# Kernel tuning notes

Hardware: AMD Instinct MI355X
Metric: run time of the kernel (lower is better)

The kernel has to match this reference:

```python
import math
import jax, jax.numpy as jnp
from jax import lax

D_MODEL = 2048
BATCH = 2
SEQ = 4096
DEPTH = 2

GRID_W = 64
CTX_LEN = 256
D_FF = 5504
N_MOD = 9
CHUNK = 128
A_WIDTH = 1024
A_GROUPS = 8
A_GROUP_DIM = A_WIDTH // A_GROUPS
B_WIDTH = 1024
B_HEAD_DIM = 64
B_HEADS = B_WIDTH // B_HEAD_DIM
DECAY_LORA = 96
ICL_LORA = 96
GATE_LORA = 256
C_HEADS = 8
C_HEAD_DIM = 64
C_WIDTH = C_HEADS * 2 * C_HEAD_DIM
BRANCH_W = 1024
N_BRANCH = 3
PROJ_SIZES = (A_WIDTH, A_WIDTH, 3 * B_WIDTH, GATE_LORA, 2 * DECAY_LORA, 2 * ICL_LORA, 3 * C_WIDTH, N_BRANCH * D_MODEL)
PROJ_W = sum(PROJ_SIZES)
ROPE_BASE = 10000.0
ROPE_AXIS_DIM = C_HEAD_DIM // 2
Q_BLOCK = 128
NORM_EPS = 1e-6
LN_X_EPS = 64e-5


def rms_norm(x, g, eps=NORM_EPS):
    x32 = x.astype(jnp.float32)
    y = x32 * lax.rsqrt(jnp.mean(x32 * x32, axis=-1, keepdims=True) + eps)
    return (y * g.astype(jnp.float32)).astype(x.dtype)


def modulate(h, shift, scale):
    return h * (1 + scale) + shift


def swiglu(h, w_in, w_out):
    gate, up = jnp.split(h @ w_in, 2, axis=-1)
    return (jax.nn.silu(gate) * up) @ w_out


def split_proj(p):
    out, start = [], 0
    for n in PROJ_SIZES:
        out.append(p[..., start:start + n])
        start += n
    return out


def conv3_centered(x, w):
    xp = jnp.pad(x, ((0, 0), (1, 1), (0, 0)))
    return xp[:, :-2] * w[0] + xp[:, 1:-1] * w[1] + xp[:, 2:] * w[2]


def rope_tables(n_tokens, dtype):
    rows = n_tokens // GRID_W
    row = jnp.repeat(jnp.arange(rows), GRID_W).astype(jnp.float32)
    col = jnp.tile(jnp.arange(GRID_W), rows).astype(jnp.float32)
    inv = 1.0 / (ROPE_BASE ** (jnp.arange(0, ROPE_AXIS_DIM, 2, dtype=jnp.float32) / ROPE_AXIS_DIM))
    ar, ac = row[:, None] * inv, col[:, None] * inv
    return tuple(t[:, None, None, :].astype(dtype) for t in (jnp.cos(ar), jnp.sin(ar), jnp.cos(ac), jnp.sin(ac)))


def _rotate(x, cos, sin):
    x1, x2 = jnp.split(x, 2, axis=-1)
    return jnp.concatenate([x1 * cos - x2 * sin, x2 * cos + x1 * sin], axis=-1)


def rope_2d(x, tabs):
    cr, sr, cc, sc = tabs
    return jnp.concatenate([_rotate(x[..., :ROPE_AXIS_DIM], cr, sr), _rotate(x[..., ROPE_AXIS_DIM:], cc, sc)], axis=-1)


def gmlp_branch(pu, pv, v_norm, ws, bs):
    bn, t, _ = pu.shape
    u = jax.nn.gelu(pu)
    v = rms_norm(jax.nn.gelu(pv).reshape(bn, t, A_GROUPS, A_GROUP_DIM), v_norm.reshape(A_GROUPS, A_GROUP_DIM))
    v = v.reshape(bn, t // CHUNK, CHUNK, A_GROUPS, A_GROUP_DIM)
    sv = jnp.einsum('gpq,bnqgc->bnpgc', ws, v) + bs.T[:, :, None]
    return u * sv.reshape(bn, t, A_WIDTH)


def rwkv_prep(p_rkv, p_w, p_a, conv_w, w0, w_up, a0, a_up, k_k, k_a):
    r, k, v = jnp.split(conv3_centered(p_rkv, conv_w), 3, axis=-1)
    bn, t, _ = r.shape
    f32 = jnp.float32
    heads = lambda z: z.astype(f32).reshape(z.shape[:-1] + (B_HEADS, B_HEAD_DIM))
    w_lo = w0 + jnp.einsum('btdr,drc->btdc', jnp.tanh(p_w.reshape(bn, t, 2, DECAY_LORA)), w_up)
    decay = jnp.exp(-jnp.exp(-jax.nn.softplus(-w_lo.astype(f32)) - 0.5))
    a = jax.nn.sigmoid((a0 + jnp.einsum('btdr,drc->btdc', p_a.reshape(bn, t, 2, ICL_LORA), a_up)).astype(f32))
    kk = heads(k * k_k)
    kk = kk * lax.rsqrt(jnp.sum(kk * kk, axis=-1, keepdims=True) + 1e-12)
    k_dir = k.astype(f32)[:, :, None, :] * (1 + (a - 1) * k_a.astype(f32))
    return (heads(r), heads(k_dir), heads(v), kk, heads(decay), heads(a))


def wkv7_scan(s0, decay, k, v, kk, a, r, reverse):
    seqs = (decay, k, v, kk, kk * a) + ((r,) if r is not None else ())
    xs = tuple(jnp.moveaxis(z, 1, 0) for z in seqs)

    def step(s, inp):
        w_t, k_t, v_t, kk_t, b_t = inp[:5]
        sa = jnp.einsum('bhvk,bhk->bhv', s, kk_t)
        s = s * w_t[:, :, None, :] - sa[..., None] * b_t[:, :, None, :] + v_t[..., None] * k_t[:, :, None, :]
        if r is None:
            return s, None
        return s, jnp.einsum('bhvk,bhk->bhv', s, inp[5])

    s, ys = lax.scan(step, s0, xs, reverse=reverse)
    return s, (None if r is None else jnp.moveaxis(ys, 0, 1))


def rwkv_bidirectional(prep_l, prep_c, ctx_out):
    r_l, kd_l, v_l, kk_l, dec_l, a_l = prep_l
    r_c, kd_c, v_c, kk_c, dec_c, a_c = prep_c
    s0 = jnp.zeros((r_l.shape[0], B_HEADS, B_HEAD_DIM, B_HEAD_DIM), jnp.float32)
    o_l, o_c = None, None
    for d in (0, 1):
        rev = d == 1
        s_c, yc_d = wkv7_scan(s0, dec_c[:, :, d], kd_c[:, :, d], v_c, kk_c, a_c[:, :, d], r_c if ctx_out else None, rev)
        _, yl_d = wkv7_scan(s_c, dec_l[:, :, d], kd_l[:, :, d], v_l, kk_l, a_l[:, :, d], r_l, rev)
        o_l = yl_d if o_l is None else o_l + yl_d
        if ctx_out:
            o_c = yc_d if o_c is None else o_c + yc_d
    return o_l, o_c


def rwkv_out(y, prep, p_g, g_up, ln_g, ln_b, r_k, out_dtype):
    r, k_dir, v = prep[0], prep[1], prep[2]
    mu = jnp.mean(y, axis=-1, keepdims=True)
    var = jnp.mean(jnp.square(y - mu), axis=-1, keepdims=True)
    y = (y - mu) * lax.rsqrt(var + LN_X_EPS) * ln_g.reshape(B_HEADS, B_HEAD_DIM) + ln_b.reshape(B_HEADS, B_HEAD_DIM)
    k_bar = 0.5 * (k_dir[:, :, 0] + k_dir[:, :, 1])
    y = y + jnp.sum(r * k_bar * r_k, axis=-1, keepdims=True) * v
    g = jax.nn.sigmoid(p_g) @ g_up
    bn, t = y.shape[:2]
    return y.reshape(bn, t, B_WIDTH).astype(out_dtype) * g


def diff_heads(p):
    q, k, v = jnp.split(p, 3, axis=-1)
    bn, t, _ = p.shape
    return (q.reshape(bn, t, C_HEADS, 2, C_HEAD_DIM), k.reshape(bn, t, C_HEADS, 2, C_HEAD_DIM),
            v.reshape(bn, t, C_HEADS, 2 * C_HEAD_DIM))


def diff_attn(q, k, v, lam):
    s = jnp.einsum('bqhjd,bkhjd->bhjqk', q, k).astype(jnp.float32) * (C_HEAD_DIM ** -0.5)
    p = jax.nn.softmax(s, axis=-1)
    attn = p[:, :, 0] - lam * p[:, :, 1]
    return jnp.einsum('bhqk,bkhe->bqhe', attn.astype(v.dtype), v)


def diff_post(o, subln, lam_init):
    return (rms_norm(o, subln) * (1.0 - lam_init)).reshape(o.shape[0], o.shape[1], C_WIDTH)


def gated_merge(ys, p_gate, b_gate, w_branch, w_out):
    gates = jnp.split(p_gate, N_BRANCH, axis=-1)
    z = jax.nn.sigmoid(gates[0] + b_gate[0]) * (ys[0] @ w_branch[0])
    for i in range(1, N_BRANCH):
        z = z + jax.nn.sigmoid(gates[i] + b_gate[i]) * (ys[i] @ w_branch[i])
    return z @ w_out


def token_mixer(h, hc, lp, lam_init, tabs, ctx_out):
    pl = split_proj(h @ lp['w_in'])
    pc = split_proj(hc @ lp['w_in'])
    ya = gmlp_branch(pl[0], pl[1], lp['gm_v_norm'], lp['gm_ws'], lp['gm_bs'])
    rw_args = (lp['rw_conv'], lp['rw_w0'], lp['rw_w_up'], lp['rw_a0'], lp['rw_a_up'], lp['rw_k_k'], lp['rw_k_a'])
    prep_l = rwkv_prep(pl[2], pl[4], pl[5], *rw_args)
    prep_c = rwkv_prep(pc[2], pc[4], pc[5], *rw_args)
    o_l, o_c = rwkv_bidirectional(prep_l, prep_c, ctx_out)
    out_args = (lp['rw_g_up'], lp['rw_ln_g'], lp['rw_ln_b'], lp['rw_r_k'])
    yb = rwkv_out(o_l, prep_l, pl[3], *out_args, h.dtype)
    lam_v = lp['da_lam'].astype(jnp.float32)
    lam = jnp.exp(jnp.sum(lam_v[0] * lam_v[1])) - jnp.exp(jnp.sum(lam_v[2] * lam_v[3])) + lam_init
    ql, kl, vl = diff_heads(pl[6])
    ql = rope_2d(rms_norm(ql, lp['da_q_norm']), tabs)
    kl = rope_2d(rms_norm(kl, lp['da_k_norm']), tabs)
    qc_raw, kc_raw, vc = diff_heads(pc[6])
    kc = rms_norm(kc_raw, lp['da_k_norm'])
    k_all = jnp.concatenate([kl, kc], axis=1)
    v_all = jnp.concatenate([vl, vc], axis=1)
    bn, t = h.shape[0], h.shape[1]
    nb = t // Q_BLOCK
    qb = jnp.moveaxis(ql.reshape(bn, nb, Q_BLOCK, C_HEADS, 2, C_HEAD_DIM), 1, 0)
    ob = lax.map(lambda qq: diff_attn(qq, k_all, v_all, lam), qb)
    o = jnp.moveaxis(ob, 0, 1).reshape(bn, t, C_HEADS, 2 * C_HEAD_DIM)
    yc = diff_post(o, lp['da_subln'], lam_init)
    y = gated_merge([ya, yb, yc], pl[7], lp['b_gate'], lp['w_branch'], lp['w_out'])
    if not ctx_out:
        return y, None
    ya_c = gmlp_branch(pc[0], pc[1], lp['gm_v_norm'], lp['gm_ws'], lp['gm_bs'])
    yb_c = rwkv_out(o_c, prep_c, pc[3], *out_args, hc.dtype)
    qc = rms_norm(qc_raw, lp['da_q_norm'])
    yc_c = diff_post(diff_attn(qc, kc, vc, lam), lp['da_subln'], lam_init)
    y_ctx = gated_merge([ya_c, yb_c, yc_c], pc[7], lp['b_gate'], lp['w_branch'], lp['w_out'])
    return y, y_ctx


def layer_forward(x, xc, mod, modc, lp, lam_init, tabs, last):
    ada = lambda m, j: m[..., j:j + 1, :]

    def half_ffn(z, m, i, w):
        hn = modulate(rms_norm(z, lp['norm_g'][i]), ada(m, 3 * i), ada(m, 3 * i + 1))
        return z + 0.5 * ada(m, 3 * i + 2) * swiglu(hn, lp['ffn_w_in'][w], lp['ffn_w_out'][w])

    x = half_ffn(x, mod, 0, 0)
    xc = half_ffn(xc, modc, 0, 0)
    h = modulate(rms_norm(x, lp['norm_g'][1]), ada(mod, 3), ada(mod, 4))
    hc = modulate(rms_norm(xc, lp['norm_g'][1]), ada(modc, 3), ada(modc, 4))
    y, yc = token_mixer(h, hc, lp, lam_init, tabs, ctx_out=not last)
    x = x + ada(mod, 5) * y
    x = half_ffn(x, mod, 2, 1)
    if not last:
        xc = xc + ada(modc, 5) * yc
        xc = half_ffn(xc, modc, 2, 1)
    return x, xc


def setup_inputs(seed: int = 0) -> dict:
    key = jax.random.key(seed)
    ks = jax.random.split(key, 32)
    nrm = lambda k, shape, s: jax.random.normal(k, shape, jnp.float32) * s
    L = DEPTH
    return {
        'x': nrm(ks[0], (BATCH, SEQ, D_MODEL), 1.0),
        'c': nrm(ks[1], (BATCH, D_MODEL), 1.0),
        'ctx': nrm(ks[2], (BATCH, CTX_LEN, D_MODEL), 1.0),
        'c_ctx': nrm(ks[3], (D_MODEL,), 1.0),
        'w_ada': nrm(ks[4], (L, D_MODEL, N_MOD * D_MODEL), 0.5 * D_MODEL ** -0.5),
        'b_ada': nrm(ks[5], (L, N_MOD * D_MODEL), 0.02),
        'norm_g': 1.0 + nrm(ks[6], (L, 3, D_MODEL), 0.02),
        'ffn_w_in': nrm(ks[7], (L, 2, D_MODEL, 2 * D_FF), D_MODEL ** -0.5),
        'ffn_w_out': nrm(ks[8], (L, 2, D_FF, D_MODEL), D_FF ** -0.5),
        'w_in': nrm(ks[9], (L, D_MODEL, PROJ_W), D_MODEL ** -0.5),
        'gm_v_norm': 1.0 + nrm(ks[10], (L, A_WIDTH), 0.02),
        'gm_ws': nrm(ks[11], (L, A_GROUPS, CHUNK, CHUNK), CHUNK ** -0.5),
        'gm_bs': 1.0 + nrm(ks[12], (L, A_GROUPS, CHUNK), 0.02),
        'rw_conv': nrm(ks[13], (L, 3, 3 * B_WIDTH), 0.3).at[:, 1].add(1.0),
        'rw_w0': nrm(ks[14], (L, 2, B_WIDTH), 0.5),
        'rw_w_up': nrm(ks[15], (L, 2, DECAY_LORA, B_WIDTH), DECAY_LORA ** -0.5),
        'rw_a0': nrm(ks[16], (L, 2, B_WIDTH), 0.5),
        'rw_a_up': nrm(ks[17], (L, 2, ICL_LORA, B_WIDTH), ICL_LORA ** -0.5),
        'rw_g_up': nrm(ks[18], (L, GATE_LORA, B_WIDTH), GATE_LORA ** -0.5),
        'rw_k_k': 1.0 + nrm(ks[19], (L, B_WIDTH), 0.1),
        'rw_k_a': 1.0 + nrm(ks[20], (L, B_WIDTH), 0.1),
        'rw_r_k': nrm(ks[21], (L, B_HEADS, B_HEAD_DIM), 0.1),
        'rw_ln_g': 1.0 + nrm(ks[22], (L, B_WIDTH), 0.02),
        'rw_ln_b': nrm(ks[23], (L, B_WIDTH), 0.02),
        'da_q_norm': 1.0 + nrm(ks[24], (L, C_HEAD_DIM), 0.02),
        'da_k_norm': 1.0 + nrm(ks[25], (L, C_HEAD_DIM), 0.02),
        'da_lam': nrm(ks[26], (L, 4, C_HEAD_DIM), 0.1),
        'da_subln': 1.0 + nrm(ks[27], (L, 2 * C_HEAD_DIM), 0.02),
        'w_branch': nrm(ks[28], (L, N_BRANCH, BRANCH_W, D_MODEL), BRANCH_W ** -0.5),
        'b_gate': nrm(ks[29], (L, N_BRANCH, D_MODEL), 0.02),
        'w_out': nrm(ks[30], (L, D_MODEL, D_MODEL), D_MODEL ** -0.5),
    }


def reference(x, c, ctx, c_ctx, w_ada, b_ada, norm_g, ffn_w_in, ffn_w_out, w_in, gm_v_norm, gm_ws, gm_bs,
              rw_conv, rw_w0, rw_w_up, rw_a0, rw_a_up, rw_g_up, rw_k_k, rw_k_a, rw_r_k, rw_ln_g, rw_ln_b,
              da_q_norm, da_k_norm, da_lam, da_subln, w_branch, b_gate, w_out):
    tabs = rope_tables(x.shape[1], x.dtype)
    xc = ctx
    for l in range(DEPTH):
        lp = dict(norm_g=norm_g[l], ffn_w_in=ffn_w_in[l], ffn_w_out=ffn_w_out[l], w_in=w_in[l],
                  gm_v_norm=gm_v_norm[l], gm_ws=gm_ws[l], gm_bs=gm_bs[l], rw_conv=rw_conv[l],
                  rw_w0=rw_w0[l], rw_w_up=rw_w_up[l], rw_a0=rw_a0[l], rw_a_up=rw_a_up[l], rw_g_up=rw_g_up[l],
                  rw_k_k=rw_k_k[l], rw_k_a=rw_k_a[l], rw_r_k=rw_r_k[l], rw_ln_g=rw_ln_g[l], rw_ln_b=rw_ln_b[l],
                  da_q_norm=da_q_norm[l], da_k_norm=da_k_norm[l], da_lam=da_lam[l], da_subln=da_subln[l],
                  w_branch=w_branch[l], b_gate=b_gate[l], w_out=w_out[l])
        mod = (jax.nn.silu(c) @ w_ada[l] + b_ada[l]).reshape(c.shape[0], N_MOD, D_MODEL)
        modc = (jax.nn.silu(c_ctx) @ w_ada[l] + b_ada[l]).reshape(N_MOD, D_MODEL)
        lam_init = 0.8 - 0.6 * math.exp(-0.3 * l)
        x, xc = layer_forward(x, xc, mod, modc, lp, lam_init, tabs, last=(l == DEPTH - 1))
    return x
```

## Files before the change

### kernel.hip

```cpp
#include <hip/hip_runtime.h>
#include <cstdio>
#include <cstdint>
namespace pg8 {
#define PG8_LAS __attribute__((address_space(3)))
typedef unsigned short bf16_t;
typedef short bf16x8 __attribute__((ext_vector_type(8)));
typedef float f32x4 __attribute__((ext_vector_type(4)));
typedef unsigned u32x4 __attribute__((ext_vector_type(4)));
constexpr int BM = 256, BK = 64, HALF = 128, HTB = HALF * BK * 2  , STAGE_BYTES = 8 * HTB, NXCD = 8, WGM = 8;

__host__ __device__ __forceinline__ int lds_byte(int r, int c) { const int st = (r >> 4) * 2 + (c >> 5), rr = r & 15, cc = c & 31, ob = rr * 64 + cc * 2; return st * 1024 + (ob ^ (((ob >> 9) & 1) << 5)); }
__host__ __device__ __forceinline__ void stage_rc(int b, int& R, int& C) { const int st = b / 1024, sb = b % 1024, swz = sb ^ (((sb >> 9) & 1) << 5); R = (st >> 1) * 16 + swz / 64; C = (st & 1) * 32 + (swz % 64) / 2; }
__host__ __device__ __forceinline__ int perm32(int rho) { const int n = rho >> 4, i = rho & 15; return 8 * (i >> 2) + 4 * n + (i & 3); }

struct Unit { int pm, pn, ks, kn, aux; };
struct Gemm { const bf16_t* A; const bf16_t* Bt; int M, N, K; };

struct StaticOrder {
    int nM, nN, nwg, G, c;
    __host__ __device__ void init(int M, int N, int G_, int c_) { nM = M / BM; nN = N / BM; nwg = nM * nN; G = G_; c = c_; }
    __host__ __device__ bool next(int i, Unit& u) const {
        const long L = (long)i * G + c; if (L >= nwg) return false;
        int wgid = (int)L; { const int q = nwg / NXCD, r = nwg % NXCD, xcd = wgid % NXCD, off = wgid / NXCD; wgid = (xcd < r ? xcd * (q + 1) : r * (q + 1) + (xcd - r) * q) + off; }
        const int nig = WGM * nN, gid = wgid / nig, fm = gid * WGM, gsz = (nM - fm) < WGM ? (nM - fm) : WGM;
        u.pm = fm + ((wgid % nig) % gsz); u.pn = (wgid % nig) / gsz; u.ks = 0; u.kn = 0; u.aux = 0; return true;
    }
    __device__ __forceinline__ void a_ready(const Unit&) const {}
    __device__ __forceinline__ void done(const Unit&) const {}
};

__device__ __forceinline__ unsigned cvt_pk_bf16(float lo, float hi) { unsigned r; asm volatile("v_cvt_pk_bf16_f32 %0, %1, %2" : "=v"(r) : "v"(lo), "v"(hi)); return r; }
typedef float f32x2 __attribute__((ext_vector_type(2)));
typedef unsigned u32x2 __attribute__((ext_vector_type(2)));
__device__ __forceinline__ float fsigmoid(float x) { return __builtin_amdgcn_rcpf(1.f + __expf(-x)); }
__device__ __forceinline__ float bflo(unsigned w) { return __builtin_bit_cast(float, w << 16); }
__device__ __forceinline__ float bfhi(unsigned w) { return __builtin_bit_cast(float, w & 0xffff0000u); }

struct EpiSwiglu {
    static constexpr bool PERM = true, AFTER_DRAIN = false;
    bf16_t* H; int ldh;
    __device__ __forceinline__ void operator()(const f32x4 (&acc)[2][2][4][2], const Unit& u, int wr, int wc, int fr, int fq) const {
        const int col0 = u.pn * HALF + wc * 32 + 8 * fq, row0 = u.pm * BM + wr * 64 + fr;
#pragma unroll
        for (int ai = 0; ai < 2; ++ai)
#pragma unroll
            for (int m = 0; m < 4; ++m) {
                const f32x4 g0 = acc[ai][0][m][0], g1 = acc[ai][0][m][1], u0 = acc[ai][1][m][0], u1 = acc[ai][1][m][1];
                float o[8];
#pragma unroll
                for (int e = 0; e < 4; ++e) { o[e] = g0[e] * fsigmoid(g0[e]) * u0[e]; o[4 + e] = g1[e] * fsigmoid(g1[e]) * u1[e]; }
                u32x4 w; w.x = cvt_pk_bf16(o[0], o[1]); w.y = cvt_pk_bf16(o[2], o[3]); w.z = cvt_pk_bf16(o[4], o[5]); w.w = cvt_pk_bf16(o[6], o[7]);
                *(u32x4*)(H + (size_t)(row0 + ai * HALF + m * 16) * ldh + col0) = w;
            }
    }
};

struct EpiResid {
    static constexpr bool PERM = true, AFTER_DRAIN = false;
    const float* xin; long din; float* out; long dout; const float* gvec; int gstride; float scale; int nlat_tiles, tiles_per_set; bf16_t* part; int nctx_rows;
    __device__ __forceinline__ void operator()(const f32x4 (&acc)[2][2][4][2], const Unit& u, int wr, int wc, int fr, int fq) const {
        const bool isctx = u.pm >= nlat_tiles;
        const int set = isctx ? 2 : (u.pm / tiles_per_set);
        const float* gv = gvec + (size_t)set * gstride;
        const int colb = u.pn * BM + wc * 32 + 8 * fq;
        const long rbase = (long)(u.pm * BM + wr * 64 + fr) * 2048 + colb;
        const float* xi = xin + rbase + (isctx ? din : 0L); float* xo = out + rbase + (isctx ? dout : 0L);
        f32x4 gg[2][2];
#pragma unroll
        for (int bj = 0; bj < 2; ++bj)
#pragma unroll
            for (int n = 0; n < 2; ++n) gg[bj][n] = *(const f32x4*)(gv + colb + bj * HALF + 4 * n) * scale;
        if (u.kn != 0) {
            bf16_t* pp = part + ((size_t)u.aux * (size_t)nctx_rows + (size_t)((u.pm - nlat_tiles) * BM + wr * 64 + fr)) * 2048 + colb;
#pragma unroll
            for (int ai = 0; ai < 2; ++ai)
#pragma unroll
                for (int m = 0; m < 4; ++m)
#pragma unroll
                    for (int bj = 0; bj < 2; ++bj) { const f32x4 v0 = gg[bj][0] * acc[ai][bj][m][0], v1 = gg[bj][1] * acc[ai][bj][m][1];
                        u32x4 w; w.x = cvt_pk_bf16(v0[0], v0[1]); w.y = cvt_pk_bf16(v0[2], v0[3]); w.z = cvt_pk_bf16(v1[0], v1[1]); w.w = cvt_pk_bf16(v1[2], v1[3]);
                        *(u32x4*)(pp + (size_t)(ai * HALF + m * 16) * 2048 + bj * HALF) = w; }
            return;
        }
#pragma unroll
        for (int ai = 0; ai < 2; ++ai) {
            f32x4 xv[4][2][2];
#pragma unroll
            for (int m = 0; m < 4; ++m)
#pragma unroll
                for (int bj = 0; bj < 2; ++bj)
#pragma unroll
                    for (int n = 0; n < 2; ++n) xv[m][bj][n] = *(const f32x4*)(xi + (size_t)(ai * HALF + m * 16) * 2048 + bj * HALF + 4 * n);
#pragma unroll
            for (int m = 0; m < 4; ++m)
#pragma unroll
                for (int bj = 0; bj < 2; ++bj)
#pragma unroll
                    for (int n = 0; n < 2; ++n) *(f32x4*)(xo + (size_t)(ai * HALF + m * 16) * 2048 + bj * HALF + 4 * n) = xv[m][bj][n] + gg[bj][n] * acc[ai][bj][m][n];
        }
    }
};
struct SplitCtxOrder {
    int G, c, nlat_tiles, nctx_tiles, nsplit, ntk;
    __device__ __forceinline__ bool next(int i, Unit& u) const {
        const int e = i * G + c, nl = nlat_tiles * 8;
        if (e < nl) { u.pm = e >> 3; u.pn = e & 7; u.ks = 0; u.kn = 0; u.aux = 0; return true; }
        const int f = e - nl; if (f >= nctx_tiles * 8 * nsplit) return false;
        const int sp = f % nsplit, t = f / nsplit, np = ntk >> 1, p0 = sp * np / nsplit, p1 = (sp + 1) * np / nsplit;
        u.pm = nlat_tiles + (t >> 3); u.pn = t & 7; u.ks = 2 * p0; u.kn = 2 * (p1 - p0); u.aux = sp; return true;
    }
    __device__ __forceinline__ void a_ready(const Unit&) const {}
    __device__ __forceinline__ void done(const Unit&) const {}
};
struct ProjOrder : StaticOrder {
    int skip_ctx;
    __device__ __forceinline__ bool next(int i, Unit& u) const {
        if (StaticOrder::next(i, u)) return true;
        if (!skip_ctx) return false;
        const long L = (long)i * G + c - nwg; if (L >= 2 * 23) return false;
        const int x = (int)L % 23; u.pm = nM + (int)L / 23; u.pn = x < 15 ? 8 + x : 27 + (x - 15); u.ks = 0; u.kn = 0; u.aux = 0; return true;
    }
};
struct LoraOrder : StaticOrder {
    __device__ __forceinline__ bool next(int i, Unit& u) const {
        if (!StaticOrder::next(i, u)) return false;
        const int sec = u.pn >> 2; int k4 = 4; asm volatile("" : "+s"(k4));
        u.ks = sec == 0 ? 0 : (sec <= 2 ? 4 : 8); u.kn = k4; return true;
    }
};

__device__ __forceinline__ float ftanh_e(float x) { return 1.f - 2.f * __builtin_amdgcn_rcpf(__expf(2.f * x) + 1.f); }
__device__ __forceinline__ float gelu_e(float x) { return 0.5f * x * (1.f + ftanh_e(0.7978845608f * (x + 0.044715f * x * x * x))); }
struct EpiProj {
    static constexpr bool PERM = true, AFTER_DRAIN = false;
    bf16_t* P; int ldp; bf16_t* ACT; bf16_t* QK; const float* qn; const float* kn; const float* rope; int nlat_rows, tseq;
    __device__ __forceinline__ void operator()(const f32x4 (&acc)[2][2][4][2], const Unit& u, int wr, int wc, int fr, int fq) const {
        const int pn = u.pn, row0 = u.pm * BM + wr * 64 + fr;
        if (pn >= 23 && pn <= 30) {
            const bool isq = pn <= 26; const int gi = (pn - 23) * 4 + wc;
            const float* gain = isq ? qn : kn;
            f32x4 gg[2][2];
#pragma unroll
            for (int bj = 0; bj < 2; ++bj)
#pragma unroll
                for (int n = 0; n < 2; ++n) gg[bj][n] = *(const f32x4*)(gain + bj * 32 + n * 16 + 4 * fq);
            const float qs = isq ? 0.18033688011112042f : 1.f;
#pragma unroll
            for (int ai = 0; ai < 2; ++ai)
#pragma unroll
                for (int m = 0; m < 4; ++m) {
                    const int row = row0 + ai * HALF + m * 16;
                    f32x4 x[2][2]; float ss = 0.f;
#pragma unroll
                    for (int bj = 0; bj < 2; ++bj)
#pragma unroll
                        for (int n = 0; n < 2; ++n) { x[bj][n] = acc[ai][bj][m][n]; ss += (x[bj][n][0] * x[bj][n][0] + x[bj][n][1] * x[bj][n][1]) + (x[bj][n][2] * x[bj][n][2] + x[bj][n][3] * x[bj][n][3]); }
                    ss += __shfl_xor(ss, 16); ss += __shfl_xor(ss, 32);
                    const float rinv = __builtin_amdgcn_rsqf(ss * (1.f / 64.f) + 1e-6f);
#pragma unroll
                    for (int bj = 0; bj < 2; ++bj)
#pragma unroll
                        for (int n = 0; n < 2; ++n) x[bj][n] = x[bj][n] * rinv * gg[bj][n];
                    if (row < nlat_rows) { const int t = row & (tseq - 1);
#pragma unroll
                        for (int bj = 0; bj < 2; ++bj) { const int p = bj == 0 ? (t >> 6) : (t & 63);
                            const f32x4 cs0 = *(const f32x4*)(rope + (p * 16 + 4 * fq) * 2), cs1 = *(const f32x4*)(rope + (p * 16 + 4 * fq) * 2 + 4);
                            const f32x4 c = {cs0[0], cs0[2], cs1[0], cs1[2]}, s = {cs0[1], cs0[3], cs1[1], cs1[3]};
                            const f32x4 a = x[bj][0], b2 = x[bj][1];
                            x[bj][0] = a * c - b2 * s; x[bj][1] = b2 * c + a * s; } }
                    bf16_t* dst = QK + (size_t)row * 2048 + gi * 64 + 8 * fq;
#pragma unroll
                    for (int bj = 0; bj < 2; ++bj) { const f32x4 v0 = x[bj][0] * qs, v1 = x[bj][1] * qs;
                        u32x4 w; w.x = cvt_pk_bf16(v0[0], v0[1]); w.y = cvt_pk_bf16(v0[2], v0[3]); w.z = cvt_pk_bf16(v1[0], v1[1]); w.w = cvt_pk_bf16(v1[2], v1[3]);
                        *(u32x4*)(dst + bj * 32) = w; }
                }
            return;
        }
        if (pn >= 20 && pn <= 22) {
#pragma unroll
            for (int bj = 0; bj < 2; ++bj) {
                const int cc = bj * HALF + wc * 32 + 8 * fq;
                int dcol, fn;
                if (pn == 20) { dcol = cc; fn = 1; }
                else if (pn == 21) { if (cc < 96) { dcol = 256 + cc; fn = 2; } else if (cc < 192) { dcol = 384 + (cc - 96); fn = 2; } else { dcol = 512 + (cc - 192); fn = 0; } }
                else { if (cc < 32) { dcol = 576 + cc; fn = 0; } else if (cc < 128) { dcol = 640 + (cc - 32); fn = 0; } else { dcol = -1; fn = 0; } }
                if (dcol < 0) continue;
#pragma unroll
                for (int ai = 0; ai < 2; ++ai)
#pragma unroll
                    for (int m = 0; m < 4; ++m) {
                        f32x4 v0 = acc[ai][bj][m][0], v1 = acc[ai][bj][m][1];
                        if (fn != 0) {
#pragma unroll
                            for (int e = 0; e < 4; ++e) { v0[e] = fn == 1 ? fsigmoid(v0[e]) : ftanh_e(v0[e]); v1[e] = fn == 1 ? fsigmoid(v1[e]) : ftanh_e(v1[e]); } }
                        u32x4 w; w.x = cvt_pk_bf16(v0[0], v0[1]); w.y = cvt_pk_bf16(v0[2], v0[3]); w.z = cvt_pk_bf16(v1[0], v1[1]); w.w = cvt_pk_bf16(v1[2], v1[3]);
                        *(u32x4*)(ACT + (size_t)(row0 + ai * HALF + m * 16) * 768 + dcol) = w;
                    }
            }
            return;
        }
        const bool dogelu = pn < 8;
        const int col0 = pn * BM + wc * 32 + 8 * fq;
#pragma unroll
        for (int ai = 0; ai < 2; ++ai)
#pragma unroll
            for (int m = 0; m < 4; ++m) {
                bf16_t* rowp = P + (size_t)(row0 + ai * HALF + m * 16) * ldp + col0;
#pragma unroll
                for (int bj = 0; bj < 2; ++bj) {
                    f32x4 v0 = acc[ai][bj][m][0], v1 = acc[ai][bj][m][1];
                    if (dogelu) {
#pragma unroll
                        for (int e = 0; e < 4; ++e) { v0[e] = gelu_e(v0[e]); v1[e] = gelu_e(v1[e]); } }
                    u32x4 w; w.x = cvt_pk_bf16(v0[0], v0[1]); w.y = cvt_pk_bf16(v0[2], v0[3]); w.z = cvt_pk_bf16(v1[0], v1[1]); w.w = cvt_pk_bf16(v1[2], v1[3]);
                    *(u32x4*)(rowp + bj * HALF) = w;
                }
            }
    }
};

struct EpiLora {
    static constexpr bool PERM = true, AFTER_DRAIN = false;
    bf16_t* LO; const float* w0; const float* a0;
    __device__ __forceinline__ void operator()(const f32x4 (&acc)[2][2][4][2], const Unit& u, int wr, int wc, int fr, int fq) const {
        const int sec = u.pn >> 2;
        const int col0 = u.pn * BM + wc * 32 + 8 * fq, row0 = u.pm * BM + wr * 64 + fr, c0 = col0 - sec * 1024;
        const float* bp = (sec <= 2 ? w0 + (sec <= 1 ? 0 : 1024) : a0 + (sec - 3) * 1024) + c0;
#pragma unroll
        for (int ai = 0; ai < 2; ++ai)
#pragma unroll
            for (int m = 0; m < 4; ++m) {
                bf16_t* rowp = LO + (size_t)(row0 + ai * HALF + m * 16) * 5120 + col0;
#pragma unroll
                for (int bj = 0; bj < 2; ++bj) {
                    f32x4 v[2];
#pragma unroll
                    for (int n = 0; n < 2; ++n) { v[n] = acc[ai][bj][m][n];
                        if (sec >= 1) { v[n] = v[n] + *(const f32x4*)(bp + bj * HALF + 4 * n);
#pragma unroll
                            for (int e = 0; e < 4; ++e) { const float s = fsigmoid(v[n][e]); v[n][e] = (sec <= 2) ? 0.8750356f * s : s; } } }
                    u32x4 w; w.x = cvt_pk_bf16(v[0][0], v[0][1]); w.y = cvt_pk_bf16(v[0][2], v[0][3]); w.z = cvt_pk_bf16(v[1][0], v[1][1]); w.w = cvt_pk_bf16(v[1][2], v[1][3]);
                    *(u32x4*)(rowp + bj * HALF) = w;
                }
                asm volatile("" ::: "memory");
            }
    }
};

struct EpiMerge {
    static constexpr bool PERM = true, AFTER_DRAIN = false;
    const bf16_t* pgate; int ldp;
    const float* bgate;
    bf16_t* ZF; bf16_t* Z; int mtiles;
    __device__ __forceinline__ void operator()(const f32x4 (&acc)[2][2][4][2], const Unit& u, int wr, int wc, int fr, int fq) const {
        const int br = u.pn >> 3, pn = u.pn & 7, pm = u.pm - mtiles * br;
        const int col0 = pn * BM + wc * 32 + 8 * fq, row0 = pm * BM + wr * 64 + fr;
        f32x4 bb[2][2];
#pragma unroll
        for (int bj = 0; bj < 2; ++bj)
#pragma unroll
            for (int n = 0; n < 2; ++n) bb[bj][n] = *(const f32x4*)(bgate + br * 2048 + col0 + bj * HALF + 4 * n);
        bf16_t* dstb = br == 2 ? Z : ZF;
#pragma unroll
        for (int ai = 0; ai < 2; ++ai) {
            u32x4 pg[4][2], zf[4][2];
#pragma unroll
            for (int m = 0; m < 4; ++m)
#pragma unroll
                for (int bj = 0; bj < 2; ++bj) { const size_t row = (size_t)(row0 + ai * HALF + m * 16);
                    pg[m][bj] = *(const u32x4*)(pgate + row * ldp + br * 2048 + col0 + bj * HALF);
                    if (br >= 1) zf[m][bj] = *(const u32x4*)(ZF + row * 2048 + col0 + bj * HALF); }
#pragma unroll
            for (int m = 0; m < 4; ++m)
#pragma unroll
                for (int bj = 0; bj < 2; ++bj) { const size_t row = (size_t)(row0 + ai * HALF + m * 16); const u32x4 q = pg[m][bj];
                    f32x4 g0, g1;
                    g0[0] = bflo(q.x); g0[1] = bfhi(q.x); g0[2] = bflo(q.y); g0[3] = bfhi(q.y); g1[0] = bflo(q.z); g1[1] = bfhi(q.z); g1[2] = bflo(q.w); g1[3] = bfhi(q.w);
                    g0 = g0 + bb[bj][0]; g1 = g1 + bb[bj][1];
                    f32x4 v0, v1;
#pragma unroll
                    for (int e = 0; e < 4; ++e) { v0[e] = fsigmoid(g0[e]) * acc[ai][bj][m][0][e]; v1[e] = fsigmoid(g1[e]) * acc[ai][bj][m][1][e]; }
                    if (br >= 1) { const u32x4 z = zf[m][bj];
                        v0[0] += bflo(z.x); v0[1] += bfhi(z.x); v0[2] += bflo(z.y); v0[3] += bfhi(z.y); v1[0] += bflo(z.z); v1[1] += bfhi(z.z); v1[2] += bflo(z.w); v1[3] += bfhi(z.w); }
                    u32x4 w; w.x = cvt_pk_bf16(v0[0], v0[1]); w.y = cvt_pk_bf16(v0[2], v0[3]); w.z = cvt_pk_bf16(v1[0], v1[1]); w.w = cvt_pk_bf16(v1[2], v1[3]);
                    *(u32x4*)(dstb + row * 2048 + col0 + bj * HALF) = w; }
        }
    }
};
struct MergeOrder {
    int G, c, mtiles, mactive;
    __device__ __forceinline__ bool next(int i, Unit& u) const {
        const int t = (i / 3) * G + c, br = i % 3; if (t >= mactive * 8) return false;
        u.pm = (t >> 3) + mtiles * br; u.pn = (t & 7) + 8 * br; u.ks = 0; u.kn = 0; u.aux = 0; return true;
    }
    __device__ __forceinline__ void a_ready(const Unit&) const {}
    __device__ __forceinline__ void done(const Unit&) const {}
};

template <class Epi, class Sched, bool ALIGN_EPI = false, bool SP2 = false>
__device__ __forceinline__ void gemm_phase(PG8_LAS unsigned char* lds, const Gemm g, const Sched& S, const Epi& E) {
    const int tid = threadIdx.x, wid = __builtin_amdgcn_readfirstlane(tid >> 6), lane = tid & 63, wr = wid >> 2, wc = wid & 3, fr = lane & 15, fq = lane >> 4;
    const int K = g.K, nt = K / BK;
    unsigned voffA[2], voffB[2];
#pragma unroll
    for (int i = 0; i < 2; ++i) { int R, C; stage_rc(tid * 16 + i * 8192, R, C); const int Rb = Epi::PERM ? ((R & ~31) + perm32(R & 31)) : R;
        voffA[i] = (unsigned)(R * K + C) * 2u; voffB[i] = (unsigned)(Rb * K + C) * 2u; }
    const size_t kstep = (size_t)(BK * 2);
    const size_t hstep = (size_t)HALF * K * 2;
    const size_t tstep = 2 * hstep;
    const unsigned ldsw = (unsigned)wid * 1024u;
    const int aoff = lds_byte(wr * 64 + fr, fq * 8), boff = lds_byte(wc * 32 + fr, fq * 8);
#define PG8_SA(b, h) (((b) * 2 + (h)) * HTB)
#define PG8_SB(b, h) ((4 + (b) * 2 + (h)) * HTB)
#define PG8_STAGE(bufoff, gbase, voff) do { _Pragma("unroll") for (int _i = 0; _i < 2; ++_i) \
        __builtin_amdgcn_global_load_lds((const unsigned*)((const char*)(gbase) + (voff)[_i]), (PG8_LAS unsigned*)(lds + (bufoff) + ldsw + _i * 8192), 16, 0, 0); } while (0)
#define PG8_LDA(dst, b, h) do { _Pragma("unroll") for (int m = 0; m < 4; ++m) _Pragma("unroll") for (int k = 0; k < 2; ++k) dst[m][k] = *(const PG8_LAS bf16x8*)(lds + PG8_SA(b, h) + aoff + m * 2048 + k * 1024); } while (0)
#define PG8_LDB(dst, b, h) do { _Pragma("unroll") for (int n = 0; n < 2; ++n) _Pragma("unroll") for (int k = 0; k < 2; ++k) dst[n][k] = *(const PG8_LAS bf16x8*)(lds + PG8_SB(b, h) + boff + n * 2048 + k * 1024); } while (0)
#define PG8_MMA(ai, bj, At, Bt) do { __builtin_amdgcn_s_setprio(1); _Pragma("unroll") for (int m = 0; m < 4; ++m) _Pragma("unroll") for (int n = 0; n < 2; ++n) _Pragma("unroll") for (int k = 0; k < 2; ++k) \
        acc[ai][bj][m][n] = __builtin_amdgcn_mfma_f32_16x16x32_bf16(Bt[n][k], At[m][k], acc[ai][bj][m][n], 0, 0, 0); __builtin_amdgcn_s_setprio(0); } while (0)
#define PG8_WAIT_V(n) asm volatile("s_waitcnt vmcnt(" #n ")" ::: "memory")
#define PG8_WAIT_L(n) asm volatile("s_waitcnt lgkmcnt(" #n ")" ::: "memory")
#define PG8_BAR __builtin_amdgcn_s_barrier()
#define PG8_SCHED __builtin_amdgcn_sched_barrier(0)
    Unit cur, nxt; int ui = 0;
    if (!S.next(0, cur)) return;
    f32x4 acc[2][2][4][2];
#pragma unroll
    for (int a = 0; a < 2; ++a)
#pragma unroll
        for (int b = 0; b < 2; ++b)
#pragma unroll
            for (int m = 0; m < 4; ++m)
#pragma unroll
                for (int n = 0; n < 2; ++n) acc[a][b][m][n] = (f32x4){0.f, 0.f, 0.f, 0.f};
    bf16x8 At[4][2], B0[2][2], B1[2][2];
    const char* cA = (const char*)g.A + (size_t)cur.pm * tstep + (size_t)cur.ks * kstep; const char* cB = (const char*)g.Bt + (size_t)cur.pn * tstep + (size_t)cur.ks * kstep;
    int ntc = cur.kn ? cur.kn : nt;
    S.a_ready(cur);
    if constexpr (SP2) {
        PG8_STAGE(PG8_SB(0, 0), cB, voffB); PG8_STAGE(PG8_SB(0, 1), cB + hstep, voffB); PG8_STAGE(PG8_SA(0, 0), cA, voffA); PG8_STAGE(PG8_SA(0, 1), cA + hstep, voffA);
        if (wr == 1) PG8_BAR;
        PG8_WAIT_V(2); PG8_BAR;
        PG8_STAGE(PG8_SB(1, 0), cB + kstep, voffB); PG8_STAGE(PG8_SA(1, 0), cA + kstep, voffA); PG8_STAGE(PG8_SB(1, 1), cB + hstep + kstep, voffB);
        PG8_WAIT_V(6); PG8_BAR;
    } else {
        PG8_STAGE(PG8_SB(0, 0), cB, voffB); PG8_STAGE(PG8_SA(0, 0), cA, voffA); PG8_STAGE(PG8_SB(0, 1), cB + hstep, voffB); PG8_STAGE(PG8_SA(0, 1), cA + hstep, voffA);
        if (wr == 1) PG8_BAR;
        PG8_WAIT_V(4); PG8_BAR;
        PG8_STAGE(PG8_SB(1, 0), cB + kstep, voffB); PG8_STAGE(PG8_SA(1, 0), cA + kstep, voffA); PG8_STAGE(PG8_SB(1, 1), cB + hstep + kstep, voffB);
        PG8_WAIT_V(6); PG8_BAR;
    }
    for (;;) {
        const bool has_next = S.next(ui + 1, nxt);
        const char* nA = has_next ? (const char*)g.A + (size_t)nxt.pm * tstep + (size_t)nxt.ks * kstep : cA; const char* nB = has_next ? (const char*)g.Bt + (size_t)nxt.pn * tstep + (size_t)nxt.ks * kstep : cB;
        for (int t = 0; t < ntc; t += 2) {
            const bool last = (t == ntc - 2);
            const char* a1 = cA + (size_t)(t + 1) * kstep;
            const char* a2 = last ? nA : cA + (size_t)(t + 2) * kstep; const char* b2 = last ? nB : cB + (size_t)(t + 2) * kstep;
            const char* a3 = a2 + kstep; const char* b3 = b2 + kstep;
            if (last && has_next) S.a_ready(nxt);
            if constexpr (SP2) {
            PG8_LDB(B0, 0, 0); PG8_LDB(B1, 0, 1); PG8_SCHED; PG8_LDA(At, 0, 0); PG8_STAGE(PG8_SA(1, 1), a1 + hstep, voffA);
            PG8_WAIT_V(8); PG8_WAIT_L(0); PG8_BAR; PG8_MMA(0, 0, At, B0); PG8_MMA(0, 1, At, B1); PG8_BAR; PG8_SCHED;
            PG8_LDA(At, 0, 1); PG8_STAGE(PG8_SB(0, 0), b2, voffB); PG8_STAGE(PG8_SB(0, 1), b2 + hstep, voffB); PG8_STAGE(PG8_SA(0, 0), a2, voffA);
            PG8_WAIT_V(8); PG8_WAIT_L(0); PG8_BAR; PG8_MMA(1, 0, At, B0); PG8_MMA(1, 1, At, B1); PG8_BAR; PG8_SCHED;
            PG8_LDB(B0, 1, 0); PG8_LDB(B1, 1, 1); PG8_SCHED; PG8_LDA(At, 1, 0); PG8_STAGE(PG8_SA(0, 1), a2 + hstep, voffA);
            PG8_WAIT_V(8); PG8_WAIT_L(0); PG8_BAR; PG8_MMA(0, 0, At, B0); PG8_MMA(0, 1, At, B1); PG8_BAR; PG8_SCHED;
            PG8_LDA(At, 1, 1); PG8_STAGE(PG8_SB(1, 0), b3, voffB); PG8_STAGE(PG8_SB(1, 1), b3 + hstep, voffB); PG8_STAGE(PG8_SA(1, 0), a3, voffA);
            PG8_WAIT_V(8); PG8_WAIT_L(0); PG8_BAR; PG8_MMA(1, 0, At, B0); PG8_MMA(1, 1, At, B1); PG8_BAR; PG8_SCHED;
            } else {
            PG8_LDB(B0, 0, 0); PG8_SCHED; PG8_LDA(At, 0, 0); PG8_STAGE(PG8_SA(1, 1), a1 + hstep, voffA);
            PG8_WAIT_L(8); PG8_BAR; PG8_WAIT_L(0); PG8_MMA(0, 0, At, B0); PG8_BAR; PG8_SCHED;
            PG8_LDB(B1, 0, 1); PG8_STAGE(PG8_SB(0, 0), b2, voffB);
            PG8_BAR; PG8_WAIT_L(0); PG8_MMA(0, 1, At, B1); PG8_BAR;
            PG8_LDA(At, 0, 1); PG8_STAGE(PG8_SA(0, 0), a2, voffA);
            PG8_BAR; PG8_WAIT_L(0); PG8_MMA(1, 0, At, B0); PG8_BAR; PG8_SCHED;
            PG8_STAGE(PG8_SB(0, 1), b2 + hstep, voffB);
            PG8_WAIT_V(6); PG8_BAR; PG8_MMA(1, 1, At, B1); PG8_BAR;
            PG8_LDB(B0, 1, 0); PG8_SCHED; PG8_LDA(At, 1, 0); PG8_STAGE(PG8_SA(0, 1), a2 + hstep, voffA);
            PG8_WAIT_L(8); PG8_BAR; PG8_WAIT_L(0); PG8_MMA(0, 0, At, B0); PG8_BAR; PG8_SCHED;
            PG8_LDB(B1, 1, 1); PG8_STAGE(PG8_SB(1, 0), b3, voffB);
            PG8_BAR; PG8_WAIT_L(0); PG8_MMA(0, 1, At, B1); PG8_BAR;
            PG8_LDA(At, 1, 1); PG8_STAGE(PG8_SA(1, 0), a3, voffA);
            PG8_BAR; PG8_WAIT_L(0); PG8_MMA(1, 0, At, B0); PG8_BAR; PG8_SCHED;
            PG8_STAGE(PG8_SB(1, 1), b3 + hstep, voffB);
            PG8_WAIT_V(6); PG8_BAR; PG8_MMA(1, 1, At, B1); PG8_BAR;
            }
        }
        if constexpr (ALIGN_EPI) { if (wr == 0) PG8_BAR; }
        if constexpr (!Epi::AFTER_DRAIN) { E(acc, cur, wr, wc, fr, fq); S.done(cur); }
        if (!has_next) break;
#pragma unroll
        for (int a = 0; a < 2; ++a)
#pragma unroll
            for (int b = 0; b < 2; ++b)
#pragma unroll
                for (int m = 0; m < 4; ++m)
#pragma unroll
                    for (int n = 0; n < 2; ++n) acc[a][b][m][n] = (f32x4){0.f, 0.f, 0.f, 0.f};
        cur = nxt; cA = nA; cB = nB; ++ui; ntc = cur.kn ? cur.kn : nt;
        if constexpr (ALIGN_EPI) { if (wr == 1) PG8_BAR; }
    }
    PG8_WAIT_V(0);
    if constexpr (!ALIGN_EPI) { if (wr == 0) PG8_BAR; }
    PG8_BAR;
    if constexpr (Epi::AFTER_DRAIN) { E.fused(acc, cur, wr, wc, fr, fq, lds, wid, lane); S.done(cur); }
#undef PG8_SA
#undef PG8_SB
#undef PG8_STAGE
#undef PG8_LDA
#undef PG8_LDB
#undef PG8_MMA
#undef PG8_WAIT_V
#undef PG8_WAIT_L
#undef PG8_BAR
#undef PG8_SCHED
}
}

constexpr int NWAVES = 8, NTHR = NWAVES * 64;
constexpr int DM = 2048, FF = 5504, FF2 = 2 * FF, NLAT = 8192, NCTX = 512, MT = NLAT + NCTX, TSEQ = 4096, TCTX = 256;
constexpr int PROJ = 14976, PROJP = 15104;
constexpr int P_U = 0, P_V = 1024, P_RKV = 2048, P_G = 5120, P_W = 5376, P_A = 5568, P_QKV = 5760, P_GATE = 8832;
constexpr int P_V2 = 31 * 256, P_GATE2 = 35 * 256;
constexpr int ACTW = 768, LOW = 5120;
constexpr int NLAYER = 2, NMOD = 9;

constexpr size_t MiB = 1u << 20;
constexpr size_t al(size_t x) { return (x + MiB - 1) / MiB * MiB; }
constexpr size_t WS_CTL = 0, CTL_ZERO_BYTES = 1 * MiB;
constexpr size_t WS_MODS = 1 * MiB;
constexpr size_t WS_ROPE = WS_MODS + al((size_t)NLAYER * 3 * NMOD * DM * 4);
constexpr size_t WS_WF1 = WS_ROPE + MiB;
constexpr size_t SZ_WF1 = (size_t)FF2 * DM * 2;
constexpr size_t WS_WF2 = WS_WF1 + al(4 * SZ_WF1);
constexpr size_t SZ_WF2 = (size_t)DM * FF * 2;
constexpr size_t WS_WIN = WS_WF2 + al(4 * SZ_WF2);
constexpr size_t SZ_WIN = (size_t)PROJP * DM * 2;
constexpr size_t WS_WLO = WS_WIN + al(2 * SZ_WIN);
constexpr size_t SZ_WLO = (size_t)LOW * ACTW * 2;
constexpr size_t WS_WBR = WS_WLO + al(2 * SZ_WLO);
constexpr size_t SZ_WBR = (size_t)3 * DM * 1024 * 2;
constexpr size_t WS_WOUT = WS_WBR + al(2 * SZ_WBR);
constexpr size_t SZ_WOUT = (size_t)DM * DM * 2;
constexpr size_t WS_XS = WS_WOUT + al(2 * SZ_WOUT);
constexpr size_t WS_XN = WS_XS + al((size_t)MT * DM * 4);
constexpr size_t WS_P = WS_XN + al((size_t)MT * DM * 2);
constexpr size_t WS_R1 = WS_P + al((size_t)MT * PROJP * 2);
constexpr size_t WS_ACT = WS_R1 + al((size_t)MT * FF * 2);
constexpr size_t WS_RKVK = WS_ACT + al((size_t)MT * ACTW * 2);
constexpr size_t WS_QK = WS_RKVK + al((size_t)MT * 4096 * 2);
constexpr size_t WS_YS = WS_QK + al((size_t)MT * DM * 2);
constexpr size_t WS_Y3 = WS_YS + al((size_t)2 * MT * 1024 * 2);
constexpr size_t WS_OJ = WS_Y3 + al((size_t)3 * MT * 1024 * 2);
constexpr size_t WS_PART = WS_OJ + al((size_t)2 * MT * 1024 * 2);
constexpr size_t WS_ZF = WS_PART + al((size_t)16 * NCTX * DM * 2);
constexpr size_t WS_IMG = WS_ZF + al((size_t)MT * DM * 2);
constexpr size_t WS_END = WS_IMG + al((size_t)64 * 136 * 22528);

constexpr int CW_TMO = 0, CW_CODE = 1, CW_BAR = 4096;

constexpr int RING_BYTES = 131072, LDSCTL_OFF = RING_BYTES, MISC_OFF = LDSCTL_OFF + 320, LDS_BYTES = 147456;

#define GAS __attribute__((address_space(1)))
#define LAS __attribute__((address_space(3)))
typedef unsigned short bf16;
typedef unsigned v4u __attribute__((ext_vector_type(4)));
typedef unsigned v2u __attribute__((ext_vector_type(2)));
typedef float f32x4 __attribute__((ext_vector_type(4)));
typedef short bf16x8 __attribute__((ext_vector_type(8)));
typedef GAS unsigned gu32;
#define RLX_AGENT __ATOMIC_RELAXED, __HIP_MEMORY_SCOPE_AGENT
__device__ __forceinline__ unsigned f2bf(float f) { unsigned u = __builtin_bit_cast(unsigned, f); return (u + 0x7fffu + ((u >> 16) & 1u)) >> 16; }
__device__ __forceinline__ unsigned pk2(float lo, float hi) { return f2bf(lo) | (f2bf(hi) << 16); }
__device__ __forceinline__ float bflo(unsigned w) { return __builtin_bit_cast(float, w << 16); }
__device__ __forceinline__ float bfhi(unsigned w) { return __builtin_bit_cast(float, w & 0xffff0000u); }
__device__ __forceinline__ float bf1(bf16 h) { return __builtin_bit_cast(float, (unsigned)h << 16); }
__device__ __forceinline__ void unpack8(const v4u w, float (&f)[8]) { f[0] = bflo(w.x); f[1] = bfhi(w.x); f[2] = bflo(w.y); f[3] = bfhi(w.y); f[4] = bflo(w.z); f[5] = bfhi(w.z); f[6] = bflo(w.w); f[7] = bfhi(w.w); }
__device__ __forceinline__ v4u pack8(const float (&f)[8]) { v4u w; w.x = pk2(f[0], f[1]); w.y = pk2(f[2], f[3]); w.z = pk2(f[4], f[5]); w.w = pk2(f[6], f[7]); return w; }
__device__ __forceinline__ float fsigm(float x) { return __builtin_amdgcn_rcpf(1.f + __expf(-x)); }
__device__ __forceinline__ float ftanh(float x) { return 1.f - 2.f * __builtin_amdgcn_rcpf(__expf(2.f * x) + 1.f); }
__device__ __forceinline__ float gelu_t(float x) { return 0.5f * x * (1.f + ftanh(0.7978845608f * (x + 0.044715f * x * x * x))); }
__device__ __forceinline__ float wave_sum(float v) {
#pragma unroll
    for (int o = 1; o < 64; o <<= 1) v += __shfl_xor(v, o);
    return v;
}
#define XB_TMO      128
#define XB_XCNT(j)  (256  + 64 * (j))
#define XB_XSUB(j)  (1280 + 64 * (j))
#define XB_XGEN(j)  (2304 + 64 * (j))
#define XB_TOP      3328
#define XB_TOPGEN   3392
#define XCD_BAR_WORDS 3456
#define XB_SPIN_CAP (1u << 18)

__device__ __forceinline__ unsigned xb_ld(unsigned* p)              { return __hip_atomic_load(p, __ATOMIC_RELAXED, __HIP_MEMORY_SCOPE_AGENT); }
__device__ __forceinline__ unsigned xb_add(unsigned* p, unsigned v) { return __hip_atomic_fetch_add(p, v, __ATOMIC_RELAXED, __HIP_MEMORY_SCOPE_AGENT); }
__device__ __forceinline__ unsigned xb_xcc_id() { return (unsigned)__builtin_amdgcn_s_getreg((3 << 11) | 20) & 0xFu; }
#define XB_SPIN(cond, bar) do { unsigned _sp = 0; while (cond) { __builtin_amdgcn_s_sleep(1); \
    if ((++_sp & 255u) == 0u) { if (xb_ld(&(bar)[XB_TMO])) break; if (_sp > XB_SPIN_CAP) { atomicAdd(&(bar)[XB_TMO], 1u); break; } } } } while (0)

struct XcdBarrier {
    unsigned* bar; unsigned x;
    volatile LAS unsigned* st;
};

__device__ __forceinline__ XcdBarrier xcd_barrier_post(unsigned* bar, volatile LAS unsigned* st) {
    XcdBarrier b; b.bar = bar; b.x = xb_xcc_id(); b.st = st;
    if (threadIdx.x == 0) (void)xb_add(&bar[XB_XCNT(b.x)], 1u);
    return b;
}
__device__ __forceinline__ void xcd_barrier_complete(unsigned* bar, unsigned x, unsigned& nloc, unsigned& nx) {
    const unsigned G = gridDim.x * gridDim.y * gridDim.z;
    unsigned sum, cnt, mine, sp = 0u;
    for (;;) {
        sum = 0u; cnt = 0u; mine = 0u;
#pragma unroll
        for (unsigned j = 0; j < 16; ++j) { const unsigned c = xb_ld(&bar[XB_XCNT(j)]); sum += c; cnt += (c > 0u) ? 1u : 0u; mine = (j == x) ? c : mine; }
        if (sum == G) break;
        __builtin_amdgcn_s_sleep(1);
        if ((++sp & 255u) == 0u) { if (xb_ld(&bar[XB_TMO])) break; if (sp > XB_SPIN_CAP) { atomicAdd(&bar[XB_TMO], 1u); break; } }
    }
    nloc = mine > 0u ? mine : 1u; nx = cnt > 0u ? cnt : 1u;
}

__device__ __forceinline__ void xcd_barrier(const XcdBarrier& b) {
    asm volatile("s_waitcnt vmcnt(0)" ::: "memory");
    __syncthreads();
    if (threadIdx.x == 0) {
        unsigned* bar = b.bar;
        __builtin_amdgcn_s_waitcnt(0);
        unsigned nloc = b.st[0], nx = b.st[1];
        if (nloc == 0u) { xcd_barrier_complete(bar, b.x, nloc, nx); b.st[0] = nloc; b.st[1] = nx; }
        const unsigned old = xb_add(&bar[XB_XSUB(b.x)], 1u);
        const unsigned gen = old / nloc;
        if (old + 1u == (gen + 1u) * nloc) {
            __builtin_amdgcn_fence(__ATOMIC_RELEASE, "agent");
            asm volatile("s_waitcnt vmcnt(0)" ::: "memory");
            const unsigned og = xb_add(&bar[XB_TOP], 1u);
            const unsigned tg = og / nx;
            if (og + 1u == (tg + 1u) * nx) xb_add(&bar[XB_TOPGEN], 1u);
            else XB_SPIN(xb_ld(&bar[XB_TOPGEN]) == tg, bar);
            __builtin_amdgcn_fence(__ATOMIC_ACQUIRE, "agent");
            xb_add(&bar[XB_XGEN(b.x)], 1u);
            asm volatile("s_waitcnt vmcnt(0)" ::: "memory");
        } else {
            XB_SPIN(xb_ld(&bar[XB_XGEN(b.x)]) == gen, bar);
            __builtin_amdgcn_fence(__ATOMIC_ACQUIRE, "agent");
            asm volatile("s_waitcnt vmcnt(0)" ::: "memory");
        }
    }
    __syncthreads();
}

struct Args { const float* in[31]; float* out; unsigned char* ws; int ph_lo, ph_hi; };
enum In { I_X = 0, I_C, I_CTX, I_CCTX, I_WADA, I_BADA, I_NORMG, I_FFNIN, I_FFNOUT, I_WIN, I_GMVN, I_GMWS, I_GMBS, I_CONV, I_W0, I_WUP, I_A0, I_AUP, I_GUP, I_KK, I_KA, I_RK, I_LNG, I_LNB,
          I_QN, I_KN, I_LAM, I_SUBLN, I_WBR, I_BGATE, I_WOUT };

__device__ __forceinline__ void ph_ada(const Args& a, int l, LAS unsigned char* lds, int tid, int vcu, int G) {
    LAS float* sc = (LAS float*)lds;
    LAS float* red = sc + 3 * 2048;
    const float* c = a.in[I_C]; const float* cc = a.in[I_CCTX];
    for (int i = tid; i < 3 * 2048; i += NTHR) { const float x = i < 4096 ? c[i] : cc[i - 4096]; sc[i] = x * fsigm(x); }
    __syncthreads();
    const int lane = tid & 63, wave = tid >> 6;
    float* mods = (float*)(a.ws + WS_MODS);
    for (int u = vcu; u < 288; u += G) {
        const int jc = u, j = jc * 64 + lane;
        const float* W = a.in[I_WADA] + (size_t)l * 2048 * 18432 + j;
        float s0 = 0.f, s1 = 0.f, s2 = 0.f;
        const int k0 = wave * 256;
#pragma unroll 16
        for (int k = 0; k < 256; ++k) { const float w = W[(size_t)(k0 + k) * 18432]; s0 += sc[k0 + k] * w; s1 += sc[2048 + k0 + k] * w; s2 += sc[4096 + k0 + k] * w; }
        red[(wave * 3 + 0) * 64 + lane] = s0; red[(wave * 3 + 1) * 64 + lane] = s1; red[(wave * 3 + 2) * 64 + lane] = s2;
        __syncthreads();
        if (wave < 3) { float s = a.in[I_BADA][(size_t)l * 18432 + j];
#pragma unroll
            for (int w8 = 0; w8 < 8; ++w8) s += red[(w8 * 3 + wave) * 64 + lane];
            mods[(size_t)(l * 3 + wave) * 18432 + j] = s; }
        __syncthreads();
    }
}
__device__ __forceinline__ void transpose_item(const float* W, int N, int sc0, bf16* WT, int Kd, int nd0, int k0, LAS float* scr, int lane, bool permq = false) {
    if (sc0 >= 0) {
#pragma unroll
        for (int i = 0; i < 32; ++i) { const int kk = 2 * i + (lane >> 5); scr[kk * 33 + (lane & 31)] = W[(size_t)(k0 + kk) * N + sc0 + (lane & 31)]; }
    } else {
#pragma unroll 8
        for (int i = 0; i < 32; ++i) { const int kk = 2 * i + (lane >> 5); scr[kk * 33 + (lane & 31)] = 0.f; }
    }
    asm volatile("s_waitcnt lgkmcnt(0)" ::: "memory");
    const int c = lane & 7;
#pragma unroll
    for (int j = 0; j < 4; ++j) { const int n = (lane >> 3) + 8 * j;
        const int ns = permq ? (((n & 7) < 4) ? 4 * (n >> 3) + (n & 7) : 16 + 4 * (n >> 3) + (n & 7) - 4) : n;
        const LAS float* s = scr + (8 * c) * 33 + ns;
        v4u o; o.x = pk2(s[0 * 33], s[1 * 33]); o.y = pk2(s[2 * 33], s[3 * 33]); o.z = pk2(s[4 * 33], s[5 * 33]); o.w = pk2(s[6 * 33], s[7 * 33]);
        *(GAS v4u*)(WT + (size_t)(nd0 + n) * Kd + k0 + 8 * c) = o; }
    asm volatile("s_waitcnt lgkmcnt(0)" ::: "memory");
}
__device__ __forceinline__ void ph_weights(const Args& a, int l, LAS unsigned char* lds, int tid, int vcu, int G) {
    const int lane = tid & 63, wave = tid >> 6;
    LAS float* scr = (LAS float*)(lds + wave * 16384);
    const int gw = vcu * NWAVES + wave, NGW = G * NWAVES;
    constexpr int I_F1 = 32 * (FF2 / 32), I_F2 = (FF / 64) * (DM / 32), I_IN = 32 * (PROJP / 32), I_BR = 16 * (DM / 32), I_WO = 32 * (DM / 32);
    constexpr int NITEMS = 2 * I_F1 + 2 * I_F2 + I_IN + 3 * I_BR + I_WO;
    unsigned char* ws = a.ws;
    for (int it = gw; it < NITEMS; it += NGW) {
        int r = it;
        if (r < 2 * I_F1) { const int mi = l * 2 + r / I_F1, q = r % I_F1, nb = q % (FF2 / 32), kb = q / (FF2 / 32), nd0 = 32 * nb, pn = nd0 >> 8, rr = nd0 & 255;
            const int sc0 = rr < 128 ? pn * 128 + rr : FF + pn * 128 + (rr - 128);
            transpose_item(a.in[I_FFNIN] + (size_t)mi * DM * FF2, FF2, sc0, (bf16*)(ws + WS_WF1 + (size_t)mi * SZ_WF1), DM, nd0, 64 * kb, scr, lane); continue; }
        r -= 2 * I_F1;
        if (r < 2 * I_F2) { const int mi = l * 2 + r / I_F2, q = r % I_F2, nb = q % (DM / 32), kb = q / (DM / 32);
            transpose_item(a.in[I_FFNOUT] + (size_t)mi * FF * DM, DM, 32 * nb, (bf16*)(ws + WS_WF2 + (size_t)mi * SZ_WF2), FF, 32 * nb, 64 * kb, scr, lane); continue; }
        r -= 2 * I_F2;
        if (r < I_IN) { const int mi = l, q = r, nb = q % (PROJP / 32), kb = q / (PROJP / 32), nd0 = 32 * nb, T = nd0 >> 8, cc = nd0 & 255;
            int sc0; bool pq = false;
            if (T <= 21) sc0 = nd0;
            else if (T == 22) sc0 = cc < 128 ? nd0 : -1;
            else if (T <= 30) { sc0 = P_QKV + ((T - 23) * 4 + ((cc >> 5) & 3)) * 64 + (cc >> 7) * 32; pq = true; }
            else if (T <= 34) sc0 = P_QKV + 2048 + (nd0 - 31 * 256);
            else sc0 = P_GATE + (nd0 - 35 * 256);
            transpose_item(a.in[I_WIN] + (size_t)mi * DM * PROJ, PROJ, sc0, (bf16*)(ws + WS_WIN + (size_t)mi * SZ_WIN), DM, nd0, 64 * kb, scr, lane, pq); continue; }
        r -= I_IN;
        if (r < 3 * I_BR) { const int mi = l * 3 + r / I_BR, q = r % I_BR, nb = q % (DM / 32), kb = q / (DM / 32);
            transpose_item(a.in[I_WBR] + (size_t)mi * 1024 * DM, DM, 32 * nb, (bf16*)(ws + WS_WBR + (size_t)mi * ((size_t)DM * 1024 * 2)), 1024, 32 * nb, 64 * kb, scr, lane); continue; }
        r -= 3 * I_BR;
        { const int mi = l, q = r, nb = q % (DM / 32), kb = q / (DM / 32);
            transpose_item(a.in[I_WOUT] + (size_t)mi * DM * DM, DM, 32 * nb, (bf16*)(ws + WS_WOUT + (size_t)mi * SZ_WOUT), DM, 32 * nb, 64 * kb, scr, lane); }
    }
}
__device__ __forceinline__ void ph_small(const Args& a, int tid, int vcu, int G) {
    unsigned char* ws = a.ws;
    const int gt = vcu * NTHR + tid, NGT = G * NTHR;
    for (int i = gt; i < NLAYER * LOW * (ACTW / 8); i += NGT) {
        const int l = i / (LOW * (ACTW / 8)), q = i % (LOW * (ACTW / 8)), n = q / (ACTW / 8), k0 = (q % (ACTW / 8)) * 8, sec = n >> 10, cc = n & 1023;
        float f[8];
#pragma unroll
        for (int e = 0; e < 8; ++e) { const int k = k0 + e; float v = 0.f;
            if (sec == 0) { if (k < 256) v = a.in[I_GUP][((size_t)l * 256 + k) * 1024 + cc]; }
            else if (sec <= 2) { const int d = sec - 1, kb = 256 + 128 * d; if (k >= kb && k < kb + 96) v = a.in[I_WUP][((size_t)(l * 2 + d) * 96 + (k - kb)) * 1024 + cc]; }
            else { const int d = sec - 3, kb = 512 + 128 * d; if (k >= kb && k < kb + 96) v = a.in[I_AUP][((size_t)(l * 2 + d) * 96 + (k - kb)) * 1024 + cc]; }
            f[e] = v; }
        *(GAS v4u*)((bf16*)(ws + WS_WLO) + ((size_t)l * LOW + n) * ACTW + k0) = pack8(f);
    }
    for (int i = gt; i < 64 * 16; i += NGT) { const int p = i >> 4, ii = i & 15;
        const float inv = exp2f(-(float)(2 * ii) * (1.f / 32.f) * 13.287712379549449f);
        const float rev = (float)p * inv * 0.15915494309189535f;
        float* rt = (float*)(ws + WS_ROPE) + 2 * i; rt[0] = __builtin_amdgcn_cosf(rev); rt[1] = __builtin_amdgcn_sinf(rev); }
}

__device__ __forceinline__ void norm_row_store(f32x4 (&v)[8], int m, const float* gain, const float* mods, int si, bf16* XN, int lane) {
    float ss = 0.f;
#pragma unroll
    for (int j = 0; j < 8; ++j) ss += (v[j].x * v[j].x + v[j].y * v[j].y) + (v[j].z * v[j].z + v[j].w * v[j].w);
    const float rinv = 1.f / sqrtf(wave_sum(ss) * (1.f / DM) + 1e-6f);
    const int set = m < TSEQ ? 0 : (m < NLAT ? 1 : 2);
    const float* sh = mods + (size_t)(set * NMOD + si) * DM; const float* scl = sh + DM;
#pragma unroll
    for (int j = 0; j < 8; ++j) { const int col = 4 * lane + 256 * j;
        const f32x4 g = *(const GAS f32x4*)(gain + col), s1 = *(const GAS f32x4*)(scl + col), s0 = *(const GAS f32x4*)(sh + col);
        const f32x4 o = (v[j] * rinv * g) * (s1 + 1.f) + s0;
        v2u w; w.x = pk2(o.x, o.y); w.y = pk2(o.z, o.w);
        *(GAS v2u*)(XN + (size_t)m * DM + col) = w; }
}
__device__ __forceinline__ void ph_norm(const float* xl, const float* xc, const float* gain, const float* mods  , int si, bf16* XN, float* xs_out, const bf16* part, int nsplit, int nrows, int gw, int NGW, int lane) {
    for (int m = gw; m < NLAT; m += 2 * NGW) {
        const int m2 = m + NGW; const bool two = m2 < NLAT;
        f32x4 v[8], u[8];
#pragma unroll
        for (int j = 0; j < 8; ++j) v[j] = *(const GAS f32x4*)(xl + (size_t)m * DM + 4 * lane + 256 * j);
        if (two) {
#pragma unroll
            for (int j = 0; j < 8; ++j) u[j] = *(const GAS f32x4*)(xl + (size_t)m2 * DM + 4 * lane + 256 * j); }
        norm_row_store(v, m, gain, mods, si, XN, lane);
        if (two) norm_row_store(u, m2, gain, mods, si, XN, lane);
    }
    if (nrows > NLAT && (gw & 3) == 0) for (int r = gw >> 2; r < NCTX; r += NGW >> 2) {
        const int m = NLAT + r;
        f32x4 v[8];
#pragma unroll
        for (int j = 0; j < 8; ++j) v[j] = *(const GAS f32x4*)(xc + (size_t)r * DM + 4 * lane + 256 * j);
        if (part != nullptr)
#pragma nounroll
        for (int s = 0; s < nsplit; s += 4) {
            v2u p[4][8];
#pragma unroll
            for (int q = 0; q < 4; ++q)
#pragma unroll
                for (int j = 0; j < 8; ++j) p[q][j] = *(const GAS v2u*)(part + ((size_t)(s + q) * NCTX + r) * DM + 4 * lane + 256 * j);
#pragma unroll
            for (int q = 0; q < 4; ++q)
#pragma unroll
                for (int j = 0; j < 8; ++j) { v[j].x += bflo(p[q][j].x); v[j].y += bfhi(p[q][j].x); v[j].z += bflo(p[q][j].y); v[j].w += bfhi(p[q][j].y); } }
#pragma unroll
        for (int j = 0; j < 8; ++j) *(GAS f32x4*)(xs_out + (size_t)m * DM + 4 * lane + 256 * j) = v[j];
        norm_row_store(v, m, gain, mods, si, XN, lane);
    }
}

struct RkvkItem { v4u x[3][3]; int m, c0; bool hp, hn; };
__device__ __forceinline__ void rkvk_load(RkvkItem& it, const bf16* P, int i) {
    const int m = i >> 7, c0 = (i & 127) * 8; it.m = m; it.c0 = c0;
    const int t = m < NLAT ? (m & (TSEQ - 1)) : ((m - NLAT) & (TCTX - 1)), tl = m < NLAT ? TSEQ : TCTX;
    it.hp = t > 0; it.hn = t < tl - 1;
#pragma unroll
    for (int sec = 0; sec < 3; ++sec) { const bf16* pc = P + (size_t)m * PROJP + P_RKV + sec * 1024 + c0;
        it.x[sec][1] = *(const GAS v4u*)pc;
        it.x[sec][0] = it.hp ? *(const GAS v4u*)(pc - PROJP) : (v4u){0u, 0u, 0u, 0u};
        it.x[sec][2] = it.hn ? *(const GAS v4u*)(pc + PROJP) : (v4u){0u, 0u, 0u, 0u}; }
}
__device__ __forceinline__ void rkvk_finish(const RkvkItem& it, bf16* RK, const float* cw, const float* kkw) {
    const int c0 = it.c0; float rkv[3][8];
#pragma unroll
    for (int sec = 0; sec < 3; ++sec) { const int col = sec * 1024 + c0; float x0[8], x1[8], x2[8];
        unpack8(it.x[sec][0], x0); unpack8(it.x[sec][1], x1); unpack8(it.x[sec][2], x2);
#pragma unroll
        for (int e = 0; e < 8; ++e) rkv[sec][e] = x1[e] * cw[3072 + col + e] + x0[e] * cw[col + e] + x2[e] * cw[2 * 3072 + col + e]; }
    float kk8[8]; float ss = 0.f;
#pragma unroll
    for (int e = 0; e < 8; ++e) { kk8[e] = rkv[1][e] * kkw[c0 + e]; ss += kk8[e] * kk8[e]; }
    ss += __shfl_xor(ss, 1); ss += __shfl_xor(ss, 2); ss += __shfl_xor(ss, 4);
    const float rinv = 1.f / sqrtf(ss + 1e-12f);
    GAS v4u* dst = (GAS v4u*)(RK + (size_t)it.m * 4096 + c0 * 4);
#pragma unroll
    for (int j = 0; j < 4; ++j) { v4u o; o.x = pk2(rkv[0][2 * j], rkv[1][2 * j]); o.y = pk2(rkv[2][2 * j], kk8[2 * j] * rinv); o.z = pk2(rkv[0][2 * j + 1], rkv[1][2 * j + 1]); o.w = pk2(rkv[2][2 * j + 1], kk8[2 * j + 1] * rinv); dst[j] = o; }
}
__device__ __forceinline__ void ph_e1(const Args& a, int l, int gt, int NGT) {
    const bf16* P = (const bf16*)(a.ws + WS_P); bf16* RK = (bf16*)(a.ws + WS_RKVK);
    const float* cw = a.in[I_CONV] + (size_t)l * 3 * 3072; const float* kkw = a.in[I_KK] + l * 1024;
    constexpr int NI = MT * 128;
    for (int i = gt; i < NI; i += 2 * NGT) {
        RkvkItem A, B; const bool two = i + NGT < NI;
        rkvk_load(A, P, i); if (two) rkvk_load(B, P, i + NGT);
        rkvk_finish(A, RK, cw, kkw); if (two) rkvk_finish(B, RK, cw, kkw);
    }
}

__device__ __forceinline__ void ph_gmlp(const Args& a, int l, LAS unsigned char* lds, int tid, int vcu, int G) {
    constexpr int VP = 136;
    LAS bf16* vnT = (LAS bf16*)lds;
    const bf16* P = (const bf16*)(a.ws + WS_P); bf16* YA = (bf16*)(a.ws + WS_Y3);
    const float* vng = a.in[I_GMVN] + l * 1024; const float* wsm = a.in[I_GMWS] + (size_t)l * 8 * 128 * 128; const float* bs = a.in[I_GMBS] + l * 8 * 128;
    const int lane = tid & 63, w = tid >> 6, fr = lane & 15, fq = lane >> 4;
    for (int u = vcu; u < (MT / 128) * 8; u += G) {
        const int n = u >> 3, g = u & 7, m0 = n * 128;
        { const int q = tid >> 2, qt = tid & 3; const bf16* src = P + (size_t)(m0 + q) * PROJP + P_V + g * 128 + qt * 32;
            float v[32]; float ss = 0.f;
#pragma unroll
            for (int j = 0; j < 4; ++j) { float f[8]; unpack8(*(const GAS v4u*)(src + 8 * j), f);
#pragma unroll
                for (int e = 0; e < 8; ++e) { const float x = f[e]; v[8 * j + e] = x; ss += x * x; } }
            ss += __shfl_xor(ss, 1); ss += __shfl_xor(ss, 2);
            const float rinv = 1.f / sqrtf(ss * (1.f / 128.f) + 1e-6f);
#pragma unroll
            for (int e = 0; e < 32; ++e) { const int c = qt * 32 + e; vnT[c * VP + q] = (bf16)f2bf(v[e] * rinv * vng[g * 128 + c]); } }
        __syncthreads();
        pg8::f32x4 acc[8];
#pragma unroll
        for (int cb = 0; cb < 8; ++cb) acc[cb] = (pg8::f32x4){0.f, 0.f, 0.f, 0.f};
#pragma unroll
        for (int ks = 0; ks < 4; ++ks) {
            const float* wr = wsm + ((size_t)g * 128 + 16 * w + fr) * 128 + ks * 32 + 8 * fq;
            const f32x4 w0 = *(const GAS f32x4*)wr, w1 = *(const GAS f32x4*)(wr + 4);
            v4u aw; aw.x = pk2(w0.x, w0.y); aw.y = pk2(w0.z, w0.w); aw.z = pk2(w1.x, w1.y); aw.w = pk2(w1.z, w1.w);
            const bf16x8 af = __builtin_bit_cast(bf16x8, aw);
#pragma unroll
            for (int cb = 0; cb < 8; ++cb) { const bf16x8 bfr = *(const LAS bf16x8*)(vnT + (cb * 16 + fr) * VP + ks * 32 + 8 * fq);
                acc[cb] = __builtin_amdgcn_mfma_f32_16x16x32_bf16(af, bfr, acc[cb], 0, 0, 0); }
        }
#pragma unroll
        for (int cb = 0; cb < 8; ++cb)
#pragma unroll
            for (int i = 0; i < 4; ++i) { const int p = 16 * w + 4 * fq + i, c = cb * 16 + fr;
                const float pu = bf1(P[(size_t)(m0 + p) * PROJP + P_U + g * 128 + c]);
                YA[(size_t)(m0 + p) * 1024 + g * 128 + c] = (bf16)f2bf(pu * (acc[cb][i] + bs[g * 128 + p])); }
        __syncthreads();
    }
}

namespace att {
using bf16x8 = __attribute__((ext_vector_type(8))) short;
using s16x4  = __attribute__((ext_vector_type(4))) short;
using f32x16 = __attribute__((ext_vector_type(16))) float;
using u32x4  = __attribute__((ext_vector_type(4))) unsigned;
constexpr int NW = 8, QBLK = 32, KVBLK = 64;
constexpr int SHM_V = KVBLK * 128 * 2, SHM_K = KVBLK * 64 * 2, SHM_ATTN = 2 * SHM_V + 2 * SHM_K + NW * 64 * 4;
#define KSWZ(row, colB) ((row) * 128 + ((colB) ^ ((((row) >> 1) & 7) << 4)))
#define SBAR() __builtin_amdgcn_sched_barrier(0)
__device__ __forceinline__ int crow(int r, int hi) { return (r & 3) + 8 * (r >> 2) + 4 * hi; }
__device__ __forceinline__ unsigned cvtpk(float lo, float hi) { unsigned r; asm volatile("v_cvt_pk_bf16_f32 %0, %1, %2" : "=v"(r) : "v"(lo), "v"(hi)); return r; }
__device__ __forceinline__ void partialSM(f32x16& p0, f32x16& p1) {
#pragma unroll
  for (int r = 0; r < 16; ++r) p0[r] = __builtin_amdgcn_exp2f(p0[r]);
}
__device__ __forceinline__ void finishSM(f32x16& p0, f32x16& p1, float& l_reg, bf16x8& pa0, bf16x8& pa1, bf16x8& pa2, bf16x8& pa3) {
#pragma unroll
  for (int r = 0; r < 16; ++r) p1[r] = __builtin_amdgcn_exp2f(p1[r]);
  float ps = 0;
#pragma unroll
  for (int r = 0; r < 16; ++r) ps += p0[r];
#pragma unroll
  for (int r = 0; r < 16; ++r) ps += p1[r];
  { auto rr = __builtin_amdgcn_permlane32_swap(__float_as_uint(ps), __float_as_uint(ps), false, false);
    ps = __uint_as_float(rr[0]) + __uint_as_float(rr[1]); }
  l_reg += ps;
#define PK4(P, BASE, OUT) do { unsigned a0 = cvtpk(P[BASE + 0], P[BASE + 1]), a1 = cvtpk(P[BASE + 2], P[BASE + 3]);   \
    unsigned b0 = cvtpk(P[BASE + 4], P[BASE + 5]), b1 = cvtpk(P[BASE + 6], P[BASE + 7]);                              \
    auto r0 = __builtin_amdgcn_permlane32_swap(a0, b0, false, false); auto r1 = __builtin_amdgcn_permlane32_swap(a1, b1, false, false); \
    u32x4 w = {r0[0], r1[0], r0[1], r1[1]}; OUT = *reinterpret_cast<bf16x8*>(&w); } while (0)
  PK4(p0, 0, pa0); PK4(p0, 8, pa1); PK4(p1, 0, pa2); PK4(p1, 8, pa3);
#undef PK4
}
__device__ __forceinline__ void qkt(f32x16& p0, f32x16& p1, const unsigned short* Ks, const bf16x8* qr, int r32, int hi) {
  p0 = f32x16{}; p1 = f32x16{};
#pragma unroll
  for (int d0 = 0; d0 < 4; ++d0) { int cb = (d0 * 16 + hi * 8) * 2;
    bf16x8 b0 = *reinterpret_cast<const bf16x8*>((const char*)Ks + KSWZ(r32, cb));
    bf16x8 b1 = *reinterpret_cast<const bf16x8*>((const char*)Ks + KSWZ(32 + r32, cb));
    p0 = __builtin_amdgcn_mfma_f32_32x32x16_bf16(b0, qr[d0], p0, 0, 0, 0);
    p1 = __builtin_amdgcn_mfma_f32_32x32x16_bf16(b1, qr[d0], p1, 0, 0, 0); }
}
__device__ __forceinline__ int v_st(int k, int c) { const int kk = (k & ~0xC) | ((k & 4) << 1) | ((k & 8) >> 1); return ((kk >> 3) * 4 + (c >> 5)) * 512 + ((kk & 7) * 32 + (c & 31)) * 2; }
__device__ __forceinline__ int v_rd_base(int lane) { return ((lane & 3) << 3) | (((lane >> 2) & 3) << 6) | (((lane >> 4) & 1) << 5) | (((lane >> 5) & 1) << 8); }
constexpr int v_rd_off(int d0, int ks, int half) { return d0 * 512 + ks * 4096 + half * 2048; }
template <int OFF> __device__ __forceinline__ s16x4 tr_read(int vb) {
  s16x4 r; asm volatile("ds_read_b64_tr_b16 %0, %1 offset:%2" : "=&v"(r) : "v"(vb), "i"(OFF) : "memory"); return r;
}
template <int D0> __device__ __forceinline__ void pv_one(f32x16& od, int vb, bf16x8 pa0, bf16x8 pa1, bf16x8 pa2, bf16x8 pa3) {
  const s16x4 l0 = tr_read<v_rd_off(D0, 0, 0)>(vb), h0 = tr_read<v_rd_off(D0, 0, 1)>(vb), l1 = tr_read<v_rd_off(D0, 1, 0)>(vb), h1 = tr_read<v_rd_off(D0, 1, 1)>(vb);
  const s16x4 l2 = tr_read<v_rd_off(D0, 2, 0)>(vb), h2 = tr_read<v_rd_off(D0, 2, 1)>(vb), l3 = tr_read<v_rd_off(D0, 3, 0)>(vb), h3 = tr_read<v_rd_off(D0, 3, 1)>(vb);
  asm volatile("s_waitcnt lgkmcnt(0)" ::: "memory"); SBAR();
#define PK(L, H) (bf16x8){L[0], L[1], L[2], L[3], H[0], H[1], H[2], H[3]}
  od = __builtin_amdgcn_mfma_f32_32x32x16_bf16(pa0, PK(l0, h0), od, 0, 0, 0);
  od = __builtin_amdgcn_mfma_f32_32x32x16_bf16(pa1, PK(l1, h1), od, 0, 0, 0);
  od = __builtin_amdgcn_mfma_f32_32x32x16_bf16(pa2, PK(l2, h2), od, 0, 0, 0);
  od = __builtin_amdgcn_mfma_f32_32x32x16_bf16(pa3, PK(l3, h3), od, 0, 0, 0);
#undef PK
}
__device__ __forceinline__ void pv_d0(f32x16* o, int vb, bf16x8 pa0, bf16x8 pa1, bf16x8 pa2, bf16x8 pa3) {
  pv_one<0>(o[0], vb, pa0, pa1, pa2, pa3); pv_one<1>(o[1], vb, pa0, pa1, pa2, pa3); pv_one<2>(o[2], vb, pa0, pa1, pa2, pa3); pv_one<3>(o[3], vb, pa0, pa1, pa2, pa3);
}
__device__ __forceinline__ void attn_unit(const unsigned short* __restrict__ Qb, const unsigned short* __restrict__ Kb, const unsigned short* __restrict__ Vb,
                                          unsigned short* __restrict__ Ob, int NT, int ntl, int klat, int kctx, char* lds) {
  constexpr int LDQ = 2048, LDKK = 2048, LDV = 15104, LDO = 1024;
  const int tid = threadIdx.x, wid = tid >> 6, lane = tid & 63, r32 = lane & 31, hi = lane >> 5;
  unsigned short* V_lds = (unsigned short*)lds; unsigned short* K_lds = (unsigned short*)(lds + 2 * SHM_V);
  float* ws = (float*)(lds + 2 * SHM_V + 2 * SHM_K) + wid * 64; float* li_l = ws;
  float l_reg = 0; f32x16 o[4] = {}; bf16x8 qr[4];
  const unsigned short* Qw = Qb + (long)(wid * QBLK + r32) * LDQ + hi * 8;
#pragma unroll
  for (int d0 = 0; d0 < 4; ++d0) qr[d0] = *reinterpret_cast<const bf16x8*>(Qw + d0 * 16);
  const int sr = tid >> 4, sc = (tid & 15) * 8, vst0 = v_st(sr, sc), vst1 = v_st(32 + sr, sc);
  const int kr = tid >> 3, kc = (tid & 7) * 8, kst = KSWZ(kr, kc * 2);
  const int vb0 = (int)(uintptr_t)V_lds + v_rd_base(lane);
  struct { bf16x8 vs0, vs1, ks0; } sr_[2];
#define KROW(t) ((t) < ntl ? klat + 64 * (t) : kctx + 64 * ((t) - ntl))
#define SLOAD(i, t) do { const long k0_ = KROW(t); sr_[i].vs0 = *reinterpret_cast<const bf16x8*>(&Vb[(k0_ + sr) * LDV + sc]); sr_[i].vs1 = *reinterpret_cast<const bf16x8*>(&Vb[(k0_ + 32 + sr) * LDV + sc]); \
    sr_[i].ks0 = *reinterpret_cast<const bf16x8*>(&Kb[(k0_ + kr) * LDKK + kc]); } while (0)
#define SWRITE(b, i) do { *(bf16x8*)((char*)V_lds + (b) * SHM_V + vst0) = sr_[i].vs0; *(bf16x8*)((char*)V_lds + (b) * SHM_V + vst1) = sr_[i].vs1; \
    *(bf16x8*)((char*)K_lds + (b) * SHM_K + kst) = sr_[i].ks0; } while (0)
#define SWAIT() asm volatile("s_waitcnt vmcnt(3)" ::: "memory")
  f32x16 pA0, pA1, pB0, pB1; bf16x8 pa0, pa1, pa2, pa3;
  constexpr int SE = 0, SO = 1;
  SLOAD(SE, 0); asm volatile("s_waitcnt vmcnt(0)" ::: "memory"); SWRITE(0, SE); __syncthreads();
  qkt(pA0, pA1, K_lds, qr, r32, hi); partialSM(pA0, pA1);
  SLOAD(SO, 1); if (2 < NT) SLOAD(SE, 2);
  SWAIT(); SWRITE(1, SO); __syncthreads();
  for (int j = 1; j + 1 < NT; j += 2) {
    SBAR(); qkt(pB0, pB1, (const unsigned short*)((char*)K_lds + SHM_K), qr, r32, hi);
    finishSM(pA0, pA1, l_reg, pa0, pa1, pa2, pa3); SBAR();
    SLOAD(SO, j + 2); SBAR();
    pv_d0(o, vb0, pa0, pa1, pa2, pa3); partialSM(pB0, pB1);
    __syncthreads(); SWAIT(); SWRITE(0, SE);
    __syncthreads();
    SBAR(); qkt(pA0, pA1, K_lds, qr, r32, hi);
    finishSM(pB0, pB1, l_reg, pa0, pa1, pa2, pa3); SBAR();
    if (j + 3 < NT) SLOAD(SE, j + 3); SBAR();
    pv_d0(o, vb0 + (int)SHM_V, pa0, pa1, pa2, pa3); partialSM(pA0, pA1);
    __syncthreads(); SWAIT(); SWRITE(1, SO);
    __syncthreads();
  }
  SBAR(); qkt(pB0, pB1, (const unsigned short*)((char*)K_lds + SHM_K), qr, r32, hi);
  finishSM(pA0, pA1, l_reg, pa0, pa1, pa2, pa3); SBAR();
  pv_d0(o, vb0, pa0, pa1, pa2, pa3); partialSM(pB0, pB1);
  __syncthreads();
  finishSM(pB0, pB1, l_reg, pa0, pa1, pa2, pa3); SBAR();
  pv_d0(o, vb0 + (int)SHM_V, pa0, pa1, pa2, pa3);
  if (hi == 0) li_l[r32] = l_reg; asm volatile("s_waitcnt lgkmcnt(0)" ::: "memory");
  float rli[16];
#pragma unroll
  for (int r = 0; r < 16; ++r) rli[r] = __builtin_amdgcn_rcpf(li_l[crow(r, hi)]);
  unsigned short* Ow = Ob + (long)(wid * QBLK) * LDO;
#pragma unroll
  for (int r = 0; r < 16; ++r) { int orow = crow(r, hi);
#pragma unroll
    for (int d0 = 0; d0 < 4; ++d0) Ow[(long)orow * LDO + d0 * 32 + r32] = (unsigned short)(cvtpk(o[d0][r] * rli[r], 0.f) & 0xffffu); }
  __syncthreads();
#undef KROW
#undef SLOAD
#undef SWRITE
#undef SWAIT
}
#undef KSWZ
#undef SBAR
}

__device__ __forceinline__ void ph_attn(const Args& a, bool ctx_out, char* lds, int widx, int wstride) {
    const unsigned short* QK = (const unsigned short*)(a.ws + WS_QK); const unsigned short* P = (const unsigned short*)(a.ws + WS_P); unsigned short* OJ = (unsigned short*)(a.ws + WS_OJ);
    const int nunits = ctx_out ? 544 : 512;
    for (int u = widx; u < nunits; u += wstride) {
        int b, hj, qrow0, NT, ntl;
        if (u < 512) { b = u >> 8; hj = (u >> 4) & 15; qrow0 = b * TSEQ + (u & 15) * 256; NT = 68; ntl = 64; }
        else { const int uu = u - 512; b = uu >> 4; hj = uu & 15; qrow0 = NLAT + b * TCTX; NT = 4; ntl = 0; }
        att::attn_unit(QK + (size_t)qrow0 * DM + hj * 64, QK + 1024 + hj * 64, P + P_V2 + (hj >> 1) * 128,
                       OJ + ((size_t)(hj & 1) * MT + qrow0) * 1024 + (hj >> 1) * 128, NT, ntl, b * TSEQ, NLAT + b * TCTX, lds);
    }
}

constexpr int SC_PSLOT = 1344, SC_BLK = 32, SC_NP = SC_BLK / 2;
__device__ __forceinline__ int scan_row(int i, int b, int d) { return i < TCTX ? NLAT + b * TCTX + (d ? TCTX - 1 - i : i) : b * TSEQ + (d ? TSEQ - 1 - (i - TCTX) : (i - TCTX)); }
typedef __amdgpu_buffer_rsrc_t rsrc_t;
typedef short s16x4 __attribute__((ext_vector_type(4)));
typedef __bf16 bf16x2_t __attribute__((ext_vector_type(2)));
typedef float f32x2_t __attribute__((ext_vector_type(2)));
__device__ __forceinline__ unsigned cvtpk_c(float lo, float hi) { f32x2_t v = {lo, hi}; bf16x2_t b = __builtin_convertvector(v, bf16x2_t); return __builtin_bit_cast(unsigned, b); }
template <int CTRL> __device__ __forceinline__ float dpp_add(float x) { return x + __builtin_bit_cast(float, __builtin_amdgcn_update_dpp(0, __builtin_bit_cast(int, x), CTRL, 0xf, 0xf, true)); }
__device__ __forceinline__ float reduce8(const float (&a)[8], int lane) {
    float b4[4], c2[2];
#pragma unroll
    for (int k = 0; k < 4; ++k) { auto rr = __builtin_amdgcn_permlane32_swap(__float_as_uint(a[2 * k]), __float_as_uint(a[2 * k + 1]), false, false); b4[k] = __uint_as_float(rr[0]) + __uint_as_float(rr[1]); }
#pragma unroll
    for (int k = 0; k < 2; ++k) { auto rr = __builtin_amdgcn_permlane16_swap(__float_as_uint(b4[2 * k]), __float_as_uint(b4[2 * k + 1]), false, false); c2[k] = __uint_as_float(rr[0]) + __uint_as_float(rr[1]); }
    const bool hi = lane & 8; const float send = hi ? c2[0] : c2[1], keep = hi ? c2[1] : c2[0];
    float d = keep + __builtin_bit_cast(float, __builtin_amdgcn_update_dpp(0, __builtin_bit_cast(int, send), 0x128, 0xf, 0xf, true));
    d = dpp_add<0xB1>(d); d = dpp_add<0x4E>(d); d = dpp_add<0x141>(d);
    return d;
}
constexpr int SC_IMG = 22528, SC_GOFF = SC_NP * SC_PSLOT;
__device__ __forceinline__ void ph_scanprep(const Args& a, int l, int gw, int NGW, int lane) {
    const bf16* LO = (const bf16*)(a.ws + WS_R1); const bf16* RK = (const bf16*)(a.ws + WS_RKVK); unsigned char* IMG = a.ws + WS_IMG;
    constexpr int NBLK = (TCTX + TSEQ) / SC_BLK;
    const int pp = (((lane >> 5) * 4 + ((lane >> 2) & 3)) * 8 + 4 * ((lane >> 4) & 1) + (lane & 3)) * 2;
    for (int it = gw; it < 64 * NBLK; it += NGW) {
        const int u = it / NBLK, blk = it - u * NBLK, b = u >> 5, h = (u >> 1) & 15, d = u & 1;
        const int m0 = scan_row(blk * SC_BLK, b, d), dir = d ? -1 : 1;
        const float kav = a.in[I_KA][l * 1024 + h * 64 + lane];
        const GAS bf16* lo = (const GAS bf16*)(LO + (size_t)m0 * LOW + 1024 + d * 1024 + h * 64 + lane);
        const GAS v2u* rk = (const GAS v2u*)(RK + ((size_t)m0 * 16 + h) * 256) + lane;
        unsigned wr[SC_BLK], ar[SC_BLK]; v2u rec[SC_BLK];
#pragma unroll
        for (int st = 0; st < SC_BLK; ++st) { wr[st] = lo[(long)st * dir * LOW]; ar[st] = lo[(long)st * dir * LOW + 2048]; rec[st] = rk[(long)st * dir * 1024]; }
        asm volatile("s_waitcnt vmcnt(0)" ::: "memory");
        unsigned char* img = IMG + (size_t)it * SC_IMG;
        float g = 1.f;
#pragma unroll
        for (int pq = 0; pq < SC_NP; ++pq) {
            const int qa = 2 * pq, qb = qa + 1;
            const float wa = __builtin_amdgcn_exp2f(-bflo(wr[qa])), wb = __builtin_amdgcn_exp2f(-bflo(wr[qb])), aa = bflo(ar[qa]), ab = bflo(ar[qb]);
            const float g0 = g, ga = g0 * wa, gb = ga * wb; g = gb;
            const float iga = __builtin_amdgcn_rcpf(ga), igb = __builtin_amdgcn_rcpf(gb);
            const float r_a = bflo(rec[qa].x), k_a = bfhi(rec[qa].x), kk_a = bfhi(rec[qa].y);
            const float r_b = bflo(rec[qb].x), k_b = bfhi(rec[qb].x), kk_b = bfhi(rec[qb].y);
            const float kdh_a = k_a * (1.f + (aa - 1.f) * kav) * iga, nbh_a = -(kk_a * aa * iga), kdh_b = k_b * (1.f + (ab - 1.f) * kav) * igb, nbh_b = -(kk_b * ab * igb);
            const float kkh_a = kk_a * g0, kkh_b = kk_b * ga, rh_a = r_a * ga, rh_b = r_b * gb;
            unsigned char* o = img + pq * SC_PSLOT;
            *(GAS v2u*)(o + lane * 8) = (v2u){pg8::cvt_pk_bf16(kdh_a, nbh_a), pg8::cvt_pk_bf16(kdh_b, nbh_b)};
            const unsigned kkp = pg8::cvt_pk_bf16(kkh_a, kkh_b), rp = pg8::cvt_pk_bf16(rh_a, rh_b);
            *(GAS bf16*)(o + 512 + pp) = (bf16)(kkp & 0xffffu); *(GAS bf16*)(o + 640 + pp) = (bf16)(kkp >> 16); *(GAS bf16*)(o + 768 + pp) = (bf16)(rp & 0xffffu); *(GAS bf16*)(o + 896 + pp) = (bf16)(rp >> 16);
            *(GAS unsigned*)(o + 1024 + lane * 4) = (rec[qa].y & 0xffffu) | (rec[qb].y << 16);
            const float pr[8] = {kdh_a * kkh_b, nbh_a * kkh_b, kdh_a * rh_a, nbh_a * rh_a, kdh_a * rh_b, nbh_a * rh_b, kdh_b * rh_b, nbh_b * rh_b};
            const float tot = reduce8(pr, lane);
            if ((lane & 7) == 0) ((GAS float*)(o + 1280))[((lane >> 5) & 1) + 2 * ((lane >> 4) & 1) + 4 * ((lane >> 3) & 1)] = tot;
        }
        ((GAS float*)(img + SC_GOFF))[lane] = g;
    }
}
__device__ __forceinline__ void scan_unit(const Args& a, int l, int u, LAS unsigned char* lds, int tid) {
    const rsrc_t YSr = __builtin_amdgcn_make_buffer_rsrc((void*)(a.ws + WS_YS), 0, 2 * MT * 1024 * 2, 0x00020000);
    const int lane = tid & 63, w = __builtin_amdgcn_readfirstlane(tid >> 6), fr = lane & 15, fq = lane >> 4;
    const int b = u >> 5, h = (u >> 1) & 15, d = u & 1;
    constexpr int NBLK = (TCTX + TSEQ) / SC_BLK;
    const unsigned char* img0 = a.ws + WS_IMG + (size_t)u * NBLK * SC_IMG;
    LAS float* ybase = (LAS float*)(lds + 3 * SC_IMG);
#define SC_DMA(blk_) do { const unsigned char* src_ = img0 + (size_t)(blk_) * SC_IMG + (w - 4) * 1024 + lane * 16; LAS unsigned char* dst_ = lds + ((blk_) % 3) * SC_IMG + (w - 4) * 1024; \
        _Pragma("unroll") for (int ch_ = 0; ch_ < 6; ++ch_) if (ch_ < 5 || w < 6) __builtin_amdgcn_global_load_lds((const unsigned*)(src_ + ch_ * 4096), (LAS unsigned*)(dst_ + ch_ * 4096), 16, 0, 0); } while (0)
    pg8::f32x4 S0 = (pg8::f32x4){0.f, 0.f, 0.f, 0.f}, S1 = S0, S2 = S0, S3 = S0;
    const unsigned mk0 = fq == 0 ? 0xffffffffu : 0u, mk1 = fq == 1 ? 0xffffffffu : 0u, mk2 = fq == 2 ? 0xffffffffu : 0u, mk3 = fq == 3 ? 0xffffffffu : 0u;
    if (w >= 4) { SC_DMA(0); SC_DMA(1); asm volatile("s_waitcnt vmcnt(0)" ::: "memory"); }
    __builtin_amdgcn_s_barrier(); asm volatile("" ::: "memory");
    for (int blk = 0; blk < NBLK; ++blk) {
        LAS unsigned char* buf = lds + (blk % 3) * SC_IMG;
        LAS float* yb = ybase + (blk & 1) * SC_BLK * 64;
        if (w < 4) {
            const int aoff = 512 + (fr & 3) * 128 + 16 * fq;
            v2u Ua, Ub_; unsigned va, vb_; bf16x8 A0a, A1a, A0b_, A1b_; pg8::f32x4 c0a, c1a, c0b_, c1b_;
#define SC_LOAD(S, pi_) do { LAS unsigned char* nb_ = buf + (pi_) * SC_PSLOT; U##S = *(const LAS v2u*)(nb_ + lane * 8); v##S = *(const LAS unsigned*)(nb_ + 1024 + (16 * w + fr) * 4); \
        A0##S = *(const LAS bf16x8*)(nb_ + aoff); A1##S = *(const LAS bf16x8*)(nb_ + aoff + 64); c0##S = *(const LAS pg8::f32x4*)(nb_ + 1280); c1##S = *(const LAS pg8::f32x4*)(nb_ + 1296); } while (0)
#define SC_DO(S, pi_) do { \
        v4u p0_, p1_; \
        p0_.x = cvtpk_c(S0[0], S0[1]); p0_.y = cvtpk_c(S0[2], S0[3]); p0_.z = cvtpk_c(S1[0], S1[1]); p0_.w = cvtpk_c(S1[2], S1[3]); \
        p1_.x = cvtpk_c(S2[0], S2[1]); p1_.y = cvtpk_c(S2[2], S2[3]); p1_.z = cvtpk_c(S3[0], S3[1]); p1_.w = cvtpk_c(S3[2], S3[3]); \
        pg8::f32x4 ac_ = __builtin_amdgcn_mfma_f32_16x16x32_bf16(A0##S, __builtin_bit_cast(bf16x8, p0_), (pg8::f32x4){0.f, 0.f, 0.f, 0.f}, 0, 0, 0); \
        ac_ = __builtin_amdgcn_mfma_f32_16x16x32_bf16(A1##S, __builtin_bit_cast(bf16x8, p1_), ac_, 0, 0, 0); \
        const float va_ = bflo(v##S), vb2_ = bfhi(v##S); \
        const float sa_a = ac_[0], sa_b = ac_[1] + c0##S[0] * va_ + c0##S[1] * sa_a; \
        const float y_a = ac_[2] + c0##S[2] * va_ + c0##S[3] * sa_a, y_b = ac_[3] + c1##S[0] * va_ + c1##S[1] * sa_a + c1##S[2] * vb2_ + c1##S[3] * sa_b; \
        yb[(2 * (pi_)) * 64 + 16 * w + fr] = y_a; yb[(2 * (pi_) + 1) * 64 + 16 * w + fr] = y_b; \
        const unsigned q1_ = cvtpk_c(va_, sa_a), q2_ = cvtpk_c(vb2_, sa_b); \
        const s16x4 ua_ = __builtin_bit_cast(s16x4, U##S); \
        S0 = __builtin_amdgcn_mfma_f32_16x16x16bf16_1k(ua_, __builtin_bit_cast(s16x4, (v2u){q1_ & mk0, q2_ & mk0}), S0, 0, 0, 0); \
        S1 = __builtin_amdgcn_mfma_f32_16x16x16bf16_1k(ua_, __builtin_bit_cast(s16x4, (v2u){q1_ & mk1, q2_ & mk1}), S1, 0, 0, 0); \
        S2 = __builtin_amdgcn_mfma_f32_16x16x16bf16_1k(ua_, __builtin_bit_cast(s16x4, (v2u){q1_ & mk2, q2_ & mk2}), S2, 0, 0, 0); \
        S3 = __builtin_amdgcn_mfma_f32_16x16x16bf16_1k(ua_, __builtin_bit_cast(s16x4, (v2u){q1_ & mk3, q2_ & mk3}), S3, 0, 0, 0); } while (0)
            SC_LOAD(a, 0);
            for (int pi = 0; pi < SC_NP; pi += 2) {
                SC_LOAD(b_, pi + 1);
                SC_DO(a, pi);
                if (pi + 2 < SC_NP) SC_LOAD(a, pi + 2);
                SC_DO(b_, pi + 1);
            }
#undef SC_LOAD
#undef SC_DO
            { const LAS float* G = (const LAS float*)(buf + SC_GOFF) + 4 * fq;
              S0 = S0 * *(const LAS pg8::f32x4*)(G); S1 = S1 * *(const LAS pg8::f32x4*)(G + 16); S2 = S2 * *(const LAS pg8::f32x4*)(G + 32); S3 = S3 * *(const LAS pg8::f32x4*)(G + 48); }
            asm volatile("s_waitcnt lgkmcnt(0)" ::: "memory");
        } else {
            const int hw = w - 4;
            if (blk + 2 < NBLK) SC_DMA(blk + 2);
            if (blk > 0) { const LAS float* ypb = ybase + ((blk - 1) & 1) * SC_BLK * 64;
                const int mp = scan_row((blk - 1) * SC_BLK, b, d), y0 = ((d * MT + mp) * 1024 + h * 64) * 2, ystep = (d ? -1 : 1) * 2048;
#pragma unroll
                for (int q = 0; q < 8; ++q) { const float yv = ypb[(8 * hw + q) * 64 + lane]; __builtin_amdgcn_raw_buffer_store_b16((unsigned short)(cvtpk_c(yv, 0.f) & 0xffffu), YSr, lane * 2, y0 + (8 * hw + q) * ystep, 0); } }
            if (blk + 2 >= NBLK) asm volatile("s_waitcnt vmcnt(0) lgkmcnt(0)" ::: "memory"); else if (hw < 2) asm volatile("s_waitcnt vmcnt(14) lgkmcnt(0)" ::: "memory"); else asm volatile("s_waitcnt vmcnt(13) lgkmcnt(0)" ::: "memory");
        }
        __builtin_amdgcn_s_barrier(); asm volatile("" ::: "memory");
    }
#undef SC_DMA
    if (w >= 4) { const int hw = w - 4; const LAS float* ypb = ybase + ((NBLK - 1) & 1) * SC_BLK * 64;
        const int mp = scan_row((NBLK - 1) * SC_BLK, b, d), y0 = ((d * MT + mp) * 1024 + h * 64) * 2, ystep = (d ? -1 : 1) * 2048;
#pragma unroll
        for (int q = 0; q < 8; ++q) { const float yv = ypb[(8 * hw + q) * 64 + lane]; __builtin_amdgcn_raw_buffer_store_b16((unsigned short)(cvtpk_c(yv, 0.f) & 0xffffu), YSr, lane * 2, y0 + (8 * hw + q) * ystep, 0); } }
    asm volatile("s_waitcnt vmcnt(0) lgkmcnt(0)" ::: "memory"); __syncthreads();
}

__device__ __forceinline__ void ph_rwkv_out(const Args& a, int l, int nrows, int gt, int NGT) {
    const bf16* OJ = (const bf16*)(a.ws + WS_OJ); bf16* YC = (bf16*)(a.ws + WS_Y3) + (size_t)2 * MT * 1024;
    const float* subln = a.in[I_SUBLN] + l * 128;
    float lam, lam_init;
    { const int lane = threadIdx.x & 63; const float* lv = a.in[I_LAM] + l * 256;
      float l1 = lv[lane] * lv[64 + lane], l2 = lv[128 + lane] * lv[192 + lane]; l1 = wave_sum(l1); l2 = wave_sum(l2);
      lam_init = 0.8f - 0.6f * __expf(-0.3f * (float)l); lam = __expf(l1) - __expf(l2) + lam_init;
      float gb = fabsf(a.in[I_QN][l * 64 + lane] * a.in[I_KN][l * 64 + lane]);
#pragma unroll
      for (int o_ = 1; o_ < 64; o_ <<= 1) gb = fmaxf(gb, __shfl_xor(gb, o_));
      if (gb > 8.f) lam = __builtin_nanf(""); }
    const bf16* LO = (const bf16*)(a.ws + WS_R1); const bf16* RK = (const bf16*)(a.ws + WS_RKVK); const bf16* YS = (const bf16*)(a.ws + WS_YS);
    bf16* YB = (bf16*)(a.ws + WS_Y3) + (size_t)MT * 1024;
    const float* ka = a.in[I_KA] + l * 1024; const float* rkw = a.in[I_RK] + l * 1024; const float* lng = a.in[I_LNG] + l * 1024; const float* lnb = a.in[I_LNB] + l * 1024;
    for (int i = gt; i < nrows * 128; i += NGT) {
        const int m = i >> 7, c0 = (i & 127) * 8;
        const v4u ya = *(const GAS v4u*)(YS + (size_t)m * 1024 + c0), yb = *(const GAS v4u*)(YS + ((size_t)MT + m) * 1024 + c0);
        const GAS v4u* rp = (const GAS v4u*)(RK + (size_t)m * 4096 + c0 * 4);
        const v4u q0 = rp[0], q1 = rp[1], q2 = rp[2], q3 = rp[3];
        const bf16* lo = LO + (size_t)m * LOW + c0;
        const v4u gw_ = *(const GAS v4u*)lo, aw0 = *(const GAS v4u*)(lo + 3072), aw1 = *(const GAS v4u*)(lo + 4096);
        const v4u pw = *(const GAS v4u*)(OJ + (size_t)m * 1024 + c0), ow = *(const GAS v4u*)(OJ + ((size_t)MT + m) * 1024 + c0);
        float yA[8], yB[8], gv[8], a0v[8], a1v[8], pv[8], ov[8];
        unpack8(ya, yA); unpack8(yb, yB); unpack8(gw_, gv); unpack8(aw0, a0v); unpack8(aw1, a1v); unpack8(pw, pv); unpack8(ow, ov);
        float y[8]; float s1 = 0.f;
#pragma unroll
        for (int e = 0; e < 8; ++e) y[e] = yA[e] + yB[e];
#pragma unroll
        for (int e = 0; e < 8; ++e) s1 += y[e];
        s1 += __shfl_xor(s1, 1); s1 += __shfl_xor(s1, 2); s1 += __shfl_xor(s1, 4);
        const float mu = s1 * (1.f / 64.f); float s2 = 0.f;
#pragma unroll
        for (int e = 0; e < 8; ++e) { y[e] -= mu; s2 += y[e] * y[e]; }
        s2 += __shfl_xor(s2, 1); s2 += __shfl_xor(s2, 2); s2 += __shfl_xor(s2, 4);
        const float rstd = 1.f / sqrtf(s2 * (1.f / 64.f) + 64e-5f);
        float r[8], k[8], v[8];
        r[0] = bflo(q0.x); k[0] = bfhi(q0.x); v[0] = bflo(q0.y); r[1] = bflo(q0.z); k[1] = bfhi(q0.z); v[1] = bflo(q0.w);
        r[2] = bflo(q1.x); k[2] = bfhi(q1.x); v[2] = bflo(q1.y); r[3] = bflo(q1.z); k[3] = bfhi(q1.z); v[3] = bflo(q1.w);
        r[4] = bflo(q2.x); k[4] = bfhi(q2.x); v[4] = bflo(q2.y); r[5] = bflo(q2.z); k[5] = bfhi(q2.z); v[5] = bflo(q2.w);
        r[6] = bflo(q3.x); k[6] = bfhi(q3.x); v[6] = bflo(q3.y); r[7] = bflo(q3.z); k[7] = bfhi(q3.z); v[7] = bflo(q3.w);
        float am[8];
#pragma unroll
        for (int e = 0; e < 8; ++e) am[e] = 0.5f * (a0v[e] + a1v[e]);
        float rk = 0.f;
#pragma unroll
        for (int e = 0; e < 8; ++e) { const int c = c0 + e; rk += r[e] * (k[e] * (1.f + (am[e] - 1.f) * ka[c])) * rkw[c]; }
        rk += __shfl_xor(rk, 1); rk += __shfl_xor(rk, 2); rk += __shfl_xor(rk, 4);
        float o[8];
#pragma unroll
        for (int e = 0; e < 8; ++e) { const int c = c0 + e; o[e] = (y[e] * rstd * lng[c] + lnb[c] + rk * v[e]) * gv[e]; }
        *(GAS v4u*)(YB + (size_t)m * 1024 + c0) = pack8(o);
        { float d[8];
#pragma unroll
          for (int e = 0; e < 8; ++e) d[e] = pv[e] - lam * ov[e];
          float ss = 0.f;
#pragma unroll
          for (int e = 0; e < 8; ++e) ss += d[e] * d[e];
          ss += __shfl_xor(ss, 1); ss += __shfl_xor(ss, 2); ss += __shfl_xor(ss, 4); ss += __shfl_xor(ss, 8);
          const float rinv = (1.f - lam_init) / sqrtf(ss * (1.f / 128.f) + 1e-6f);
#pragma unroll
          for (int e = 0; e < 8; ++e) d[e] = d[e] * rinv * subln[(c0 & 127) + e];
          *(GAS v4u*)(YC + (size_t)m * 1024 + c0) = pack8(d); }
    }
}

constexpr int PH_PER_LAYER = 14, NPH = 1 + NLAYER * PH_PER_LAYER;
#define IN(k) (lo <= (k) && (k) < hi)
#define SEAM(k) do { if (IN(k) && IN((k) + 1)) xcd_barrier(bar); } while (0)
#ifndef ONLY_PH
#define ONLY_PH -1
#endif
#define INL(k) ((ONLY_PH < 0 || ONLY_PH == (k)) && IN(pb + (k)))
#define SEAML(k) SEAM(pb + (k))
#ifndef PROBE_REP
#define PROBE_REP 0
#endif
#define REPL(k) for (int rep_ = 0; rep_ < (((PROBE_REP) >> (k)) & 1) + 1; ++rep_)
template <int l> __device__ __forceinline__ void layer_body(const Args& args, LAS unsigned char* lds, unsigned char* lds_raw, unsigned char* ws, const XcdBarrier& bar, int lo, int hi, int tid, int lane, int G, int bx, int vcu, int gw, int NGW, int gt, int NGT) {
        const int pb = 1 + l * PH_PER_LAYER;
        const bool last = (l == NLAYER - 1);
        float* XS = (float*)(ws + WS_XS); pg8::bf16_t* PART = (pg8::bf16_t*)(ws + WS_PART);
        const float* mods = (const float*)(ws + WS_MODS) + (size_t)l * 3 * NMOD * DM;
        const float* normg = args.in[I_NORMG] + (size_t)l * 3 * DM;
        pg8::bf16_t* XN = (pg8::bf16_t*)(ws + WS_XN);
        pg8::bf16_t* Hb = (pg8::bf16_t*)(ws + WS_R1);
        const float* xl0 = (l == 0) ? args.in[I_X] : XS; const float* xc0 = (l == 0) ? args.in[I_CTX] : XS + (size_t)NLAT * DM;

        if (INL(0)) REPL(0) ph_norm(xl0, xc0, normg, mods, 0, (bf16*)XN, XS, l == 0 ? nullptr : PART, 16, MT, gw, NGW, lane);
        SEAML(0);
        if (INL(1)) REPL(1) { pg8::Gemm g{XN, (const pg8::bf16_t*)(ws + WS_WF1 + (size_t)(l * 2 + 0) * SZ_WF1), MT, FF2, DM}; pg8::StaticOrder S; S.init(MT, FF2, G, bx);
            pg8::EpiSwiglu E{Hb, FF}; pg8::gemm_phase<pg8::EpiSwiglu, pg8::StaticOrder, true, true>(lds, g, S, E); }
        SEAML(1);
        if (INL(2)) REPL(2) { pg8::Gemm g{Hb, (const pg8::bf16_t*)(ws + WS_WF2 + (size_t)(l * 2 + 0) * SZ_WF2), MT, DM, FF}; pg8::SplitCtxOrder S{G, vcu, NLAT / 256, NCTX / 256, 16, FF / 64};
            pg8::EpiResid E{xl0, (long)((xc0 - (size_t)NLAT * DM) - xl0), XS, 0L, mods + 2 * DM, NMOD * DM, 0.5f, NLAT / 256, TSEQ / 256, PART, NCTX};
            pg8::gemm_phase<pg8::EpiResid, pg8::SplitCtxOrder, true, true>(lds, g, S, E); }
        SEAML(2);
        if (INL(3)) REPL(3) ph_norm(XS, XS + (size_t)NLAT * DM, normg + DM, mods, 3, (bf16*)XN, XS, PART, 16, MT, gw, NGW, lane);
        SEAML(3);
        if (INL(4)) REPL(4) { pg8::Gemm g{XN, (const pg8::bf16_t*)(ws + WS_WIN + (size_t)l * SZ_WIN), MT, PROJP, DM}; pg8::ProjOrder S; S.init(last ? NLAT : MT, PROJP, G, bx); S.skip_ctx = last ? 1 : 0;
            pg8::EpiProj E{(pg8::bf16_t*)(ws + WS_P), PROJP, (pg8::bf16_t*)(ws + WS_ACT), (pg8::bf16_t*)(ws + WS_QK), args.in[I_QN] + l * 64, args.in[I_KN] + l * 64, (const float*)(ws + WS_ROPE), NLAT, TSEQ};
            pg8::gemm_phase<pg8::EpiProj, pg8::ProjOrder, true, true>(lds, g, S, E); }
        SEAML(4);
        if (INL(5)) REPL(5) { pg8::Gemm g{(const pg8::bf16_t*)(ws + WS_ACT), (const pg8::bf16_t*)(ws + WS_WLO + (size_t)l * SZ_WLO), MT, LOW, ACTW}; pg8::LoraOrder S; S.init(MT, LOW, G, bx);
            pg8::EpiLora E{(pg8::bf16_t*)(ws + WS_R1), args.in[I_W0] + l * 2048, args.in[I_A0] + l * 2048}; pg8::gemm_phase<pg8::EpiLora, pg8::LoraOrder, true, true>(lds, g, S, E);
            ph_e1(args, l, gt, NGT); }
        SEAML(5);
        if (INL(6)) REPL(6) ph_scanprep(args, l, gw, NGW, lane);
        SEAML(6);
        if (INL(7)) REPL(7) {
            if (bx < 64) scan_unit(args, l, bx, lds, tid);
            else { ph_attn(args, !last, (char*)lds_raw, bx - 64, G - 64); __syncthreads(); ph_gmlp(args, l, lds, tid, bx - 64, G - 64); }
        }
        SEAML(7);
        if (INL(8)) REPL(8) ph_rwkv_out(args, l, last ? NLAT : MT, gt, NGT);
        SEAML(8);
        if (INL(9)) REPL(9) { pg8::Gemm g{(const pg8::bf16_t*)(ws + WS_Y3), (const pg8::bf16_t*)(ws + WS_WBR + (size_t)l * SZ_WBR), 3 * MT, 3 * DM, 1024}; pg8::MergeOrder S{G, bx, MT / 256, last ? NLAT / 256 : MT / 256};
            pg8::EpiMerge E{(const pg8::bf16_t*)(ws + WS_P) + P_GATE2, PROJP, args.in[I_BGATE] + (size_t)l * 3 * DM, (pg8::bf16_t*)(ws + WS_ZF), XN, MT / 256};
            pg8::gemm_phase<pg8::EpiMerge, pg8::MergeOrder, true, true>(lds, g, S, E); }
        SEAML(9);
        if (INL(10)) REPL(10) { pg8::Gemm g{XN, (const pg8::bf16_t*)(ws + WS_WOUT + (size_t)l * SZ_WOUT), MT, DM, DM}; pg8::SplitCtxOrder S{G, vcu, NLAT / 256, last ? 0 : NCTX / 256, 8, DM / 64};
            pg8::EpiResid E{XS, 0L, XS, 0L, mods + 5 * DM, NMOD * DM, 1.0f, NLAT / 256, TSEQ / 256, PART, NCTX};
            pg8::gemm_phase<pg8::EpiResid, pg8::SplitCtxOrder, true, true>(lds, g, S, E); }
        SEAML(10);
        if (INL(11)) REPL(11) ph_norm(XS, XS + (size_t)NLAT * DM, normg + 2 * DM, mods, 6, (bf16*)XN, XS, PART, 8, last ? NLAT : MT, gw, NGW, lane);
        SEAML(11);
        if (INL(12)) REPL(12) { pg8::Gemm g{XN, (const pg8::bf16_t*)(ws + WS_WF1 + (size_t)(l * 2 + 1) * SZ_WF1), MT, FF2, DM}; pg8::StaticOrder S; S.init(last ? NLAT : MT, FF2, G, bx);
            pg8::EpiSwiglu E{Hb, FF}; pg8::gemm_phase<pg8::EpiSwiglu, pg8::StaticOrder, true, true>(lds, g, S, E); }
        SEAML(12);
        if (INL(13)) REPL(13) { pg8::Gemm g{Hb, (const pg8::bf16_t*)(ws + WS_WF2 + (size_t)(l * 2 + 1) * SZ_WF2), MT, DM, FF}; pg8::SplitCtxOrder S{G, vcu, NLAT / 256, last ? 0 : NCTX / 256, 16, FF / 64};
            pg8::EpiResid E{XS, 0L, last ? args.out : XS, 0L, mods + 8 * DM, NMOD * DM, 0.5f, NLAT / 256, TSEQ / 256, PART, NCTX};
            pg8::gemm_phase<pg8::EpiResid, pg8::SplitCtxOrder, true, true>(lds, g, S, E); }
        SEAML(13);
    }
__global__ void __launch_bounds__(NTHR, 2) fwd(Args args) {
    extern __shared__ __attribute__((aligned(16))) unsigned char lds_raw[];
    LAS unsigned char* lds = (LAS unsigned char*)lds_raw;
    const int tid = threadIdx.x, lane = tid & 63, wave = __builtin_amdgcn_readfirstlane(tid >> 6);
    const int G = gridDim.x; const int bx = blockIdx.x; const int vcu = (G % 8 == 0) ? (bx % 8) * (G / 8) + bx / 8 : bx;
    const int gw = vcu * NWAVES + wave, NGW = G * NWAVES, gt = vcu * NTHR + tid, NGT = G * NTHR;
    unsigned char* ws = args.ws;
    volatile LAS unsigned* MISC = (volatile LAS unsigned*)(lds + MISC_OFF);
    for (int u = tid; u < (LDS_BYTES - LDSCTL_OFF) / 4; u += NTHR) ((LAS unsigned*)(lds + LDSCTL_OFF))[u] = 0u;
    __syncthreads();
    const int lo = args.ph_lo, hi = args.ph_hi;
    const bool multi = (hi - lo) > 1;
    XcdBarrier bar; bar.bar = (unsigned*)(ws + WS_CTL) + CW_BAR; bar.x = 0; bar.st = nullptr;
    if (multi) bar = xcd_barrier_post((unsigned*)(ws + WS_CTL) + CW_BAR, MISC + 8);

    if ((ONLY_PH < 0 || ONLY_PH == 100) && IN(0)) REPL(16) {
        ph_ada(args, 0, lds, tid, vcu, G); __syncthreads(); ph_ada(args, 1, lds, tid, vcu, G); __syncthreads(); ph_weights(args, 0, lds, tid, vcu, G); ph_weights(args, 1, lds, tid, vcu, G); ph_small(args, tid, vcu, G); }
    SEAM(0);

    layer_body<0>(args, lds, lds_raw, ws, bar, lo, hi, tid, lane, G, bx, vcu, gw, NGW, gt, NGT);
    layer_body<1>(args, lds, lds_raw, ws, bar, lo, hi, tid, lane, G, bx, vcu, gw, NGW, gt, NGT);
#undef IN
#undef SEAM
}

#ifndef MK_PER_PHASE
#define MK_PER_PHASE 0
#endif
extern "C" void kernel_launch(void* const* d_in, const int* in_sizes, int n_in, void* d_out, int out_size, void* d_ws, size_t ws_size, hipStream_t stream) {
    static int grid = 0;
    if (grid == 0) {
        if (n_in != 31 || in_sizes[0] != NLAT * DM || out_size != NLAT * DM || ws_size < WS_END) {
            fprintf(stderr, "kernel_launch: unexpected shapes: n_in %d in0 %d out %d ws %zu (need %zu); nothing launched\n", n_in, n_in > 0 ? in_sizes[0] : -1, out_size, ws_size, (size_t)WS_END); grid = -1; return; }
        int dev = 0, cus = 0, per_cu = 0;
        if (hipGetDevice(&dev) != hipSuccess || hipDeviceGetAttribute(&cus, hipDeviceAttributeMultiprocessorCount, dev) != hipSuccess) { grid = -1; return; }
        if (hipFuncSetAttribute((const void*)fwd, hipFuncAttributeMaxDynamicSharedMemorySize, LDS_BYTES) != hipSuccess) { fprintf(stderr, "kernel_launch: hipFuncSetAttribute failed\n"); grid = -1; return; }
        if (hipOccupancyMaxActiveBlocksPerMultiprocessor(&per_cu, (const void*)fwd, NTHR, LDS_BYTES) != hipSuccess || per_cu < 1) fprintf(stderr, "kernel_launch: occupancy query says %d\n", per_cu);
        (void)hipGetLastError();
        grid = cus;
    }
    if (grid < 0) return;
    (void)hipMemsetAsync((char*)d_ws + WS_CTL, 0, CTL_ZERO_BYTES, stream);
    Args a{};
    for (int i = 0; i < 31; ++i) a.in[i] = (const float*)d_in[i];
    a.out = (float*)d_out; a.ws = (unsigned char*)d_ws;
#if MK_PER_PHASE
    for (int p = 0; p < NPH; ++p) { a.ph_lo = p; a.ph_hi = p + 1; hipLaunchKernelGGL(fwd, dim3(grid), dim3(NTHR), LDS_BYTES, stream, a); }
#else
    a.ph_lo = 0; a.ph_hi = NPH; hipLaunchKernelGGL(fwd, dim3(grid), dim3(NTHR), LDS_BYTES, stream, a);
#endif
}
```

Measured before the change: 5.171 ms.

## Fuse scan prep into scan, rebalance attention/gMLP work, restructure merge and norm phases

Several independent changes land together. The separate scan-prep phase is removed and its work folded into the scan unit, which drops one grid-wide barrier. Attention units are redistributed so that context units fill lightly loaded blocks, and the gMLP work goes only to those blocks. The merge GEMM writes context partials to a scratch buffer that the out-projection reduces, and the norm gains a fully unrolled four-row path plus a cooperative context-row path. Smaller edits merge the two ada-modulation loops into one pass, swap the MFMA operands in gMLP for vectorised epilogue stores, and use two-row batching in rwkv_out. Together these add complexity and risk correctness problems in the new scheduling and partial-sum paths.

Result: faster. 4.874 ms (-5.7%).

```diff
diff --git a/kernel.hip b/kernel.hip
--- a/kernel.hip
+++ b/kernel.hip
@@ -252,6 +252,7 @@
     const bf16_t* pgate; int ldp;
     const float* bgate;
     bf16_t* ZF; bf16_t* Z; int mtiles;
+    bf16_t* ZP; long zp_off;
     __device__ __forceinline__ void operator()(const f32x4 (&acc)[2][2][4][2], const Unit& u, int wr, int wc, int fr, int fq) const {
         const int br = u.pn >> 3, pn = u.pn & 7, pm = u.pm - mtiles * br;
         const int col0 = pn * BM + wc * 32 + 8 * fq, row0 = pm * BM + wr * 64 + fr;
@@ -260,7 +261,8 @@
         for (int bj = 0; bj < 2; ++bj)
 #pragma unroll
             for (int n = 0; n < 2; ++n) bb[bj][n] = *(const f32x4*)(bgate + br * 2048 + col0 + bj * HALF + 4 * n);
-        bf16_t* dstb = br == 2 ? Z : ZF;
+        const bool part = u.aux != 0, rd = br >= 1 && !part;
+        bf16_t* dstb = part ? ZP + ((long)br * 512 + zp_off) * 2048 : (br == 2 ? Z : ZF);
 #pragma unroll
         for (int ai = 0; ai < 2; ++ai) {
             u32x4 pg[4][2], zf[4][2];
@@ -269,7 +271,7 @@
 #pragma unroll
                 for (int bj = 0; bj < 2; ++bj) { const size_t row = (size_t)(row0 + ai * HALF + m * 16);
                     pg[m][bj] = *(const u32x4*)(pgate + row * ldp + br * 2048 + col0 + bj * HALF);
-                    if (br >= 1) zf[m][bj] = *(const u32x4*)(ZF + row * 2048 + col0 + bj * HALF); }
+                    if (rd) zf[m][bj] = *(const u32x4*)(ZF + row * 2048 + col0 + bj * HALF); }
 #pragma unroll
             for (int m = 0; m < 4; ++m)
 #pragma unroll
@@ -280,7 +282,7 @@
                     f32x4 v0, v1;
 #pragma unroll
                     for (int e = 0; e < 4; ++e) { v0[e] = fsigmoid(g0[e]) * acc[ai][bj][m][0][e]; v1[e] = fsigmoid(g1[e]) * acc[ai][bj][m][1][e]; }
-                    if (br >= 1) { const u32x4 z = zf[m][bj];
+                    if (rd) { const u32x4 z = zf[m][bj];
                         v0[0] += bflo(z.x); v0[1] += bfhi(z.x); v0[2] += bflo(z.y); v0[3] += bfhi(z.y); v1[0] += bflo(z.z); v1[1] += bfhi(z.z); v1[2] += bflo(z.w); v1[3] += bfhi(z.w); }
                     u32x4 w; w.x = cvt_pk_bf16(v0[0], v0[1]); w.y = cvt_pk_bf16(v0[2], v0[3]); w.z = cvt_pk_bf16(v1[0], v1[1]); w.w = cvt_pk_bf16(v1[2], v1[3]);
                     *(u32x4*)(dstb + row * 2048 + col0 + bj * HALF) = w; }
@@ -288,10 +290,13 @@
     }
 };
 struct MergeOrder {
-    int G, c, mtiles, mactive;
+    int G, c, mtiles, nlat_tiles, nctx_units;
     __device__ __forceinline__ bool next(int i, Unit& u) const {
-        const int t = (i / 3) * G + c, br = i % 3; if (t >= mactive * 8) return false;
-        u.pm = (t >> 3) + mtiles * br; u.pn = (t & 7) + 8 * br; u.ks = 0; u.kn = 0; u.aux = 0; return true;
+        const int ntl = nlat_tiles * 8; int nl = (ntl - c + G - 1) / G; nl = nl < 0 ? 0 : nl;
+        u.ks = 0; u.kn = 0;
+        if (i < 3 * nl) { const int t = (i / 3) * G + c, br = i % 3; u.pm = (t >> 3) + mtiles * br; u.pn = (t & 7) + 8 * br; u.aux = 0; return true; }
+        const int e = (i - 3 * nl) * G + c; if (e >= nctx_units) return false;
+        const int t = ntl + e / 3, br = e % 3; u.pm = (t >> 3) + mtiles * br; u.pn = (t & 7) + 8 * br; u.aux = 1; return true;
     }
     __device__ __forceinline__ void a_ready(const Unit&) const {}
     __device__ __forceinline__ void done(const Unit&) const {}
@@ -558,7 +563,7 @@
 enum In { I_X = 0, I_C, I_CTX, I_CCTX, I_WADA, I_BADA, I_NORMG, I_FFNIN, I_FFNOUT, I_WIN, I_GMVN, I_GMWS, I_GMBS, I_CONV, I_W0, I_WUP, I_A0, I_AUP, I_GUP, I_KK, I_KA, I_RK, I_LNG, I_LNB,
           I_QN, I_KN, I_LAM, I_SUBLN, I_WBR, I_BGATE, I_WOUT };
 
-__device__ __forceinline__ void ph_ada(const Args& a, int l, LAS unsigned char* lds, int tid, int vcu, int G) {
+__device__ __forceinline__ void ph_ada(const Args& a, LAS unsigned char* lds, int tid, int vcu, int G) {
     LAS float* sc = (LAS float*)lds;
     LAS float* red = sc + 3 * 2048;
     const float* c = a.in[I_C]; const float* cc = a.in[I_CCTX];
@@ -566,12 +571,12 @@
     __syncthreads();
     const int lane = tid & 63, wave = tid >> 6;
     float* mods = (float*)(a.ws + WS_MODS);
-    for (int u = vcu; u < 288; u += G) {
-        const int jc = u, j = jc * 64 + lane;
+    for (int u = vcu; u < NLAYER * 288; u += G) {
+        const int l = u / 288, jc = u - l * 288, j = jc * 64 + lane;
         const float* W = a.in[I_WADA] + (size_t)l * 2048 * 18432 + j;
         float s0 = 0.f, s1 = 0.f, s2 = 0.f;
         const int k0 = wave * 256;
-#pragma unroll 16
+#pragma unroll 32
         for (int k = 0; k < 256; ++k) { const float w = W[(size_t)(k0 + k) * 18432]; s0 += sc[k0 + k] * w; s1 += sc[2048 + k0 + k] * w; s2 += sc[4096 + k0 + k] * w; }
         red[(wave * 3 + 0) * 64 + lane] = s0; red[(wave * 3 + 1) * 64 + lane] = s1; red[(wave * 3 + 2) * 64 + lane] = s2;
         __syncthreads();
@@ -666,7 +671,28 @@
         v2u w; w.x = pk2(o.x, o.y); w.y = pk2(o.z, o.w);
         *(GAS v2u*)(XN + (size_t)m * DM + col) = w; }
 }
-__device__ __forceinline__ void ph_norm(const float* xl, const float* xc, const float* gain, const float* mods  , int si, bf16* XN, float* xs_out, const bf16* part, int nsplit, int nrows, int gw, int NGW, int lane) {
+__device__ __forceinline__ void ph_norm(const float* xl, const float* xc, const float* gain, const float* mods  , int si, bf16* XN, float* xs_out, const bf16* part, int nsplit, int nrows, int gw, int NGW, int lane, LAS float* red) {
+    if (NLAT == 4 * NGW) {
+        f32x4 v[4][8];
+#pragma unroll
+        for (int q = 0; q < 4; ++q)
+#pragma unroll
+            for (int j = 0; j < 8; ++j) v[q][j] = *(const GAS f32x4*)(xl + (size_t)(gw + q * NGW) * DM + 4 * lane + 256 * j);
+        float rinv[4];
+#pragma unroll
+        for (int q = 0; q < 4; ++q) { float ss = 0.f;
+#pragma unroll
+            for (int j = 0; j < 8; ++j) ss += (v[q][j].x * v[q][j].x + v[q][j].y * v[q][j].y) + (v[q][j].z * v[q][j].z + v[q][j].w * v[q][j].w);
+            rinv[q] = 1.f / sqrtf(wave_sum(ss) * (1.f / DM) + 1e-6f); }
+        const float* sh0 = mods + (size_t)(0 * NMOD + si) * DM; const float* sh1 = mods + (size_t)(1 * NMOD + si) * DM;
+#pragma unroll
+        for (int j = 0; j < 8; ++j) { const int col = 4 * lane + 256 * j;
+            const f32x4 g = *(const GAS f32x4*)(gain + col), a0 = *(const GAS f32x4*)(sh0 + DM + col) + 1.f, b0 = *(const GAS f32x4*)(sh0 + col), a1 = *(const GAS f32x4*)(sh1 + DM + col) + 1.f, b1 = *(const GAS f32x4*)(sh1 + col);
+#pragma unroll
+            for (int q = 0; q < 4; ++q) { const f32x4 o = (v[q][j] * rinv[q] * g) * (q < 2 ? a0 : a1) + (q < 2 ? b0 : b1);
+                v2u w; w.x = pk2(o.x, o.y); w.y = pk2(o.z, o.w);
+                *(GAS v2u*)(XN + (size_t)(gw + q * NGW) * DM + col) = w; } }
+    } else
     for (int m = gw; m < NLAT; m += 2 * NGW) {
         const int m2 = m + NGW; const bool two = m2 < NLAT;
         f32x4 v[8], u[8];
@@ -678,6 +704,30 @@
         norm_row_store(v, m, gain, mods, si, XN, lane);
         if (two) norm_row_store(u, m2, gain, mods, si, XN, lane);
     }
+    if (nrows > NLAT && NCTX * 4 == NGW) {
+        const int wave = gw & 7, r = gw >> 2, m = NLAT + r, col = (gw & 3) * 512 + 8 * lane;
+        f32x4 x0 = *(const GAS f32x4*)(xc + (size_t)r * DM + col), x1 = *(const GAS f32x4*)(xc + (size_t)r * DM + col + 4);
+        if (part != nullptr)
+#pragma nounroll
+        for (int s = 0; s < nsplit; s += 8) {
+            v4u p[8];
+#pragma unroll
+            for (int q = 0; q < 8; ++q) p[q] = *(const GAS v4u*)(part + ((size_t)(s + q) * NCTX + r) * DM + col);
+#pragma unroll
+            for (int q = 0; q < 8; ++q) { x0.x += bflo(p[q].x); x0.y += bfhi(p[q].x); x0.z += bflo(p[q].y); x0.w += bfhi(p[q].y); x1.x += bflo(p[q].z); x1.y += bfhi(p[q].z); x1.z += bflo(p[q].w); x1.w += bfhi(p[q].w); } }
+        *(GAS f32x4*)(xs_out + (size_t)m * DM + col) = x0; *(GAS f32x4*)(xs_out + (size_t)m * DM + col + 4) = x1;
+        const float ss = wave_sum((x0.x * x0.x + x0.y * x0.y) + (x0.z * x0.z + x0.w * x0.w) + (x1.x * x1.x + x1.y * x1.y) + (x1.z * x1.z + x1.w * x1.w));
+        if (lane == 0) red[wave] = ss;
+        __syncthreads();
+        const LAS float* rq = red + (wave & 4);
+        const float rinv = 1.f / sqrtf(((rq[0] + rq[1]) + (rq[2] + rq[3])) * (1.f / DM) + 1e-6f);
+        const float* sh = mods + (size_t)(2 * NMOD + si) * DM; const float* scl = sh + DM;
+        const f32x4 g0 = *(const GAS f32x4*)(gain + col), g1 = *(const GAS f32x4*)(gain + col + 4), s10 = *(const GAS f32x4*)(scl + col), s11 = *(const GAS f32x4*)(scl + col + 4), s00 = *(const GAS f32x4*)(sh + col), s01 = *(const GAS f32x4*)(sh + col + 4);
+        const f32x4 o0 = (x0 * rinv * g0) * (s10 + 1.f) + s00, o1 = (x1 * rinv * g1) * (s11 + 1.f) + s01;
+        v4u w; w.x = pk2(o0.x, o0.y); w.y = pk2(o0.z, o0.w); w.z = pk2(o1.x, o1.y); w.w = pk2(o1.z, o1.w);
+        *(GAS v4u*)(XN + (size_t)m * DM + col) = w;
+        __syncthreads();
+    } else
     if (nrows > NLAT && (gw & 3) == 0) for (int r = gw >> 2; r < NCTX; r += NGW >> 2) {
         const int m = NLAT + r;
         f32x4 v[8];
@@ -769,14 +819,17 @@
             const bf16x8 af = __builtin_bit_cast(bf16x8, aw);
 #pragma unroll
             for (int cb = 0; cb < 8; ++cb) { const bf16x8 bfr = *(const LAS bf16x8*)(vnT + (cb * 16 + fr) * VP + ks * 32 + 8 * fq);
-                acc[cb] = __builtin_amdgcn_mfma_f32_16x16x32_bf16(af, bfr, acc[cb], 0, 0, 0); }
+                acc[cb] = __builtin_amdgcn_mfma_f32_16x16x32_bf16(bfr, af, acc[cb], 0, 0, 0); }
         }
-#pragma unroll
-        for (int cb = 0; cb < 8; ++cb)
-#pragma unroll
-            for (int i = 0; i < 4; ++i) { const int p = 16 * w + 4 * fq + i, c = cb * 16 + fr;
-                const float pu = bf1(P[(size_t)(m0 + p) * PROJP + P_U + g * 128 + c]);
-                YA[(size_t)(m0 + p) * 1024 + g * 128 + c] = (bf16)f2bf(pu * (acc[cb][i] + bs[g * 128 + p])); }
+        { const int p = 16 * w + fr; const float bsp = bs[g * 128 + p];
+          const bf16* pup = P + (size_t)(m0 + p) * PROJP + P_U + g * 128 + 4 * fq; bf16* yap = YA + (size_t)(m0 + p) * 1024 + g * 128 + 4 * fq;
+          v2u pu[8];
+#pragma unroll
+          for (int cb = 0; cb < 8; ++cb) pu[cb] = *(const GAS v2u*)(pup + cb * 16);
+#pragma unroll
+          for (int cb = 0; cb < 8; ++cb) { v2u o;
+              o.x = pk2(bflo(pu[cb].x) * (acc[cb][0] + bsp), bfhi(pu[cb].x) * (acc[cb][1] + bsp)); o.y = pk2(bflo(pu[cb].y) * (acc[cb][2] + bsp), bfhi(pu[cb].y) * (acc[cb][3] + bsp));
+              *(GAS v2u*)(yap + cb * 16) = o; } }
         __syncthreads();
     }
 }
@@ -908,141 +961,170 @@
 #undef SBAR
 }
 
-__device__ __forceinline__ void ph_attn(const Args& a, bool ctx_out, char* lds, int widx, int wstride) {
+__device__ __forceinline__ void ph_attn_one(const Args& a, int u, char* lds) {
     const unsigned short* QK = (const unsigned short*)(a.ws + WS_QK); const unsigned short* P = (const unsigned short*)(a.ws + WS_P); unsigned short* OJ = (unsigned short*)(a.ws + WS_OJ);
-    const int nunits = ctx_out ? 544 : 512;
-    for (int u = widx; u < nunits; u += wstride) {
-        int b, hj, qrow0, NT, ntl;
-        if (u < 512) { b = u >> 8; hj = (u >> 4) & 15; qrow0 = b * TSEQ + (u & 15) * 256; NT = 68; ntl = 64; }
-        else { const int uu = u - 512; b = uu >> 4; hj = uu & 15; qrow0 = NLAT + b * TCTX; NT = 4; ntl = 0; }
-        att::attn_unit(QK + (size_t)qrow0 * DM + hj * 64, QK + 1024 + hj * 64, P + P_V2 + (hj >> 1) * 128,
-                       OJ + ((size_t)(hj & 1) * MT + qrow0) * 1024 + (hj >> 1) * 128, NT, ntl, b * TSEQ, NLAT + b * TCTX, lds);
-    }
-}
-
-constexpr int SC_PSLOT = 1344, SC_BLK = 32, SC_NP = SC_BLK / 2;
+    int b, hj, qrow0, NT, ntl;
+    if (u < 512) { b = u >> 8; hj = (u >> 4) & 15; qrow0 = b * TSEQ + (u & 15) * 256; NT = 68; ntl = 64; }
+    else { const int uu = u - 512; b = uu >> 4; hj = uu & 15; qrow0 = NLAT + b * TCTX; NT = 4; ntl = 0; }
+    att::attn_unit(QK + (size_t)qrow0 * DM + hj * 64, QK + 1024 + hj * 64, P + P_V2 + (hj >> 1) * 128,
+                   OJ + ((size_t)(hj & 1) * MT + qrow0) * 1024 + (hj >> 1) * 128, NT, ntl, b * TSEQ, NLAT + b * TCTX, lds);
+}
+__device__ __forceinline__ void ph_attn(const Args& a, char* lds, int u0, int ustep, int uend, int cu) {
+    bool done = false;
+    for (int u = u0; !done; u += ustep) { int uu = u; if (u >= uend) { if (cu < 0) break; uu = 512 + cu; done = true; } ph_attn_one(a, uu, lds); }
+}
+
 __device__ __forceinline__ int scan_row(int i, int b, int d) { return i < TCTX ? NLAT + b * TCTX + (d ? TCTX - 1 - i : i) : b * TSEQ + (d ? TSEQ - 1 - (i - TCTX) : (i - TCTX)); }
 typedef __amdgpu_buffer_rsrc_t rsrc_t;
 typedef short s16x4 __attribute__((ext_vector_type(4)));
 typedef __bf16 bf16x2_t __attribute__((ext_vector_type(2)));
 typedef float f32x2_t __attribute__((ext_vector_type(2)));
 __device__ __forceinline__ unsigned cvtpk_c(float lo, float hi) { f32x2_t v = {lo, hi}; bf16x2_t b = __builtin_convertvector(v, bf16x2_t); return __builtin_bit_cast(unsigned, b); }
-template <int CTRL> __device__ __forceinline__ float dpp_add(float x) { return x + __builtin_bit_cast(float, __builtin_amdgcn_update_dpp(0, __builtin_bit_cast(int, x), CTRL, 0xf, 0xf, true)); }
-__device__ __forceinline__ float reduce8(const float (&a)[8], int lane) {
-    float b4[4], c2[2];
-#pragma unroll
-    for (int k = 0; k < 4; ++k) { auto rr = __builtin_amdgcn_permlane32_swap(__float_as_uint(a[2 * k]), __float_as_uint(a[2 * k + 1]), false, false); b4[k] = __uint_as_float(rr[0]) + __uint_as_float(rr[1]); }
-#pragma unroll
-    for (int k = 0; k < 2; ++k) { auto rr = __builtin_amdgcn_permlane16_swap(__float_as_uint(b4[2 * k]), __float_as_uint(b4[2 * k + 1]), false, false); c2[k] = __uint_as_float(rr[0]) + __uint_as_float(rr[1]); }
-    const bool hi = lane & 8; const float send = hi ? c2[0] : c2[1], keep = hi ? c2[1] : c2[0];
-    float d = keep + __builtin_bit_cast(float, __builtin_amdgcn_update_dpp(0, __builtin_bit_cast(int, send), 0x128, 0xf, 0xf, true));
-    d = dpp_add<0xB1>(d); d = dpp_add<0x4E>(d); d = dpp_add<0x141>(d);
-    return d;
-}
-constexpr int SC_IMG = 22528, SC_GOFF = SC_NP * SC_PSLOT;
-__device__ __forceinline__ void ph_scanprep(const Args& a, int l, int gw, int NGW, int lane) {
-    const bf16* LO = (const bf16*)(a.ws + WS_R1); const bf16* RK = (const bf16*)(a.ws + WS_RKVK); unsigned char* IMG = a.ws + WS_IMG;
-    constexpr int NBLK = (TCTX + TSEQ) / SC_BLK;
-    const int pp = (((lane >> 5) * 4 + ((lane >> 2) & 3)) * 8 + 4 * ((lane >> 4) & 1) + (lane & 3)) * 2;
-    for (int it = gw; it < 64 * NBLK; it += NGW) {
-        const int u = it / NBLK, blk = it - u * NBLK, b = u >> 5, h = (u >> 1) & 15, d = u & 1;
-        const int m0 = scan_row(blk * SC_BLK, b, d), dir = d ? -1 : 1;
-        const float kav = a.in[I_KA][l * 1024 + h * 64 + lane];
-        const GAS bf16* lo = (const GAS bf16*)(LO + (size_t)m0 * LOW + 1024 + d * 1024 + h * 64 + lane);
-        const GAS v2u* rk = (const GAS v2u*)(RK + ((size_t)m0 * 16 + h) * 256) + lane;
-        unsigned wr[SC_BLK], ar[SC_BLK]; v2u rec[SC_BLK];
-#pragma unroll
-        for (int st = 0; st < SC_BLK; ++st) { wr[st] = lo[(long)st * dir * LOW]; ar[st] = lo[(long)st * dir * LOW + 2048]; rec[st] = rk[(long)st * dir * 1024]; }
-        asm volatile("s_waitcnt vmcnt(0)" ::: "memory");
-        unsigned char* img = IMG + (size_t)it * SC_IMG;
-        float g = 1.f;
-#pragma unroll
-        for (int pq = 0; pq < SC_NP; ++pq) {
-            const int qa = 2 * pq, qb = qa + 1;
-            const float wa = __builtin_amdgcn_exp2f(-bflo(wr[qa])), wb = __builtin_amdgcn_exp2f(-bflo(wr[qb])), aa = bflo(ar[qa]), ab = bflo(ar[qb]);
-            const float g0 = g, ga = g0 * wa, gb = ga * wb; g = gb;
-            const float iga = __builtin_amdgcn_rcpf(ga), igb = __builtin_amdgcn_rcpf(gb);
-            const float r_a = bflo(rec[qa].x), k_a = bfhi(rec[qa].x), kk_a = bfhi(rec[qa].y);
-            const float r_b = bflo(rec[qb].x), k_b = bfhi(rec[qb].x), kk_b = bfhi(rec[qb].y);
-            const float kdh_a = k_a * (1.f + (aa - 1.f) * kav) * iga, nbh_a = -(kk_a * aa * iga), kdh_b = k_b * (1.f + (ab - 1.f) * kav) * igb, nbh_b = -(kk_b * ab * igb);
-            const float kkh_a = kk_a * g0, kkh_b = kk_b * ga, rh_a = r_a * ga, rh_b = r_b * gb;
-            unsigned char* o = img + pq * SC_PSLOT;
-            *(GAS v2u*)(o + lane * 8) = (v2u){pg8::cvt_pk_bf16(kdh_a, nbh_a), pg8::cvt_pk_bf16(kdh_b, nbh_b)};
-            const unsigned kkp = pg8::cvt_pk_bf16(kkh_a, kkh_b), rp = pg8::cvt_pk_bf16(rh_a, rh_b);
-            *(GAS bf16*)(o + 512 + pp) = (bf16)(kkp & 0xffffu); *(GAS bf16*)(o + 640 + pp) = (bf16)(kkp >> 16); *(GAS bf16*)(o + 768 + pp) = (bf16)(rp & 0xffffu); *(GAS bf16*)(o + 896 + pp) = (bf16)(rp >> 16);
-            *(GAS unsigned*)(o + 1024 + lane * 4) = (rec[qa].y & 0xffffu) | (rec[qb].y << 16);
-            const float pr[8] = {kdh_a * kkh_b, nbh_a * kkh_b, kdh_a * rh_a, nbh_a * rh_a, kdh_a * rh_b, nbh_a * rh_b, kdh_b * rh_b, nbh_b * rh_b};
-            const float tot = reduce8(pr, lane);
-            if ((lane & 7) == 0) ((GAS float*)(o + 1280))[((lane >> 5) & 1) + 2 * ((lane >> 4) & 1) + 4 * ((lane >> 3) & 1)] = tot;
-        }
-        ((GAS float*)(img + SC_GOFF))[lane] = g;
-    }
-}
+constexpr int CS_SLOT = 12288, CS_NSLOT = 8, CS_OFF_A1 = 0, CS_OFF_RH = 2048, CS_OFF_MT = 4352, CS_OFF_Q = 4864, CS_OFF_P = 5376, CS_OFF_KB = 5888, CS_OFF_V = 9984, CS_OFF_G = 12032;
+constexpr int CS_PITCH = 144, CS_SCR0 = CS_NSLOT * CS_SLOT, CS_SCR = 8192, CS_S_KK = 0, CS_S_KD = 2304, CS_S_NB = 4608, CS_S_U = 6912;
+static_assert(CS_SCR0 + 4 * CS_SCR <= RING_BYTES, "scan LDS");
+__device__ __forceinline__ pg8::f32x4 mfma32(bf16x8 a_, bf16x8 b_, pg8::f32x4 c_) { return __builtin_amdgcn_mfma_f32_16x16x32_bf16(a_, b_, c_, 0, 0, 0); }
+__device__ __forceinline__ pg8::f32x4 mfma16(v2u a_, v2u b_, pg8::f32x4 c_) { return __builtin_amdgcn_mfma_f32_16x16x16bf16_1k(__builtin_bit_cast(s16x4, a_), __builtin_bit_cast(s16x4, b_), c_, 0, 0, 0); }
+__device__ __forceinline__ v2u pack4(const pg8::f32x4 x) { return (v2u){cvtpk_c(x[0], x[1]), cvtpk_c(x[2], x[3])}; }
 __device__ __forceinline__ void scan_unit(const Args& a, int l, int u, LAS unsigned char* lds, int tid) {
-    const rsrc_t YSr = __builtin_amdgcn_make_buffer_rsrc((void*)(a.ws + WS_YS), 0, 2 * MT * 1024 * 2, 0x00020000);
     const int lane = tid & 63, w = __builtin_amdgcn_readfirstlane(tid >> 6), fr = lane & 15, fq = lane >> 4;
     const int b = u >> 5, h = (u >> 1) & 15, d = u & 1;
-    constexpr int NBLK = (TCTX + TSEQ) / SC_BLK;
-    const unsigned char* img0 = a.ws + WS_IMG + (size_t)u * NBLK * SC_IMG;
-    LAS float* ybase = (LAS float*)(lds + 3 * SC_IMG);
-#define SC_DMA(blk_) do { const unsigned char* src_ = img0 + (size_t)(blk_) * SC_IMG + (w - 4) * 1024 + lane * 16; LAS unsigned char* dst_ = lds + ((blk_) % 3) * SC_IMG + (w - 4) * 1024; \
-        _Pragma("unroll") for (int ch_ = 0; ch_ < 6; ++ch_) if (ch_ < 5 || w < 6) __builtin_amdgcn_global_load_lds((const unsigned*)(src_ + ch_ * 4096), (LAS unsigned*)(dst_ + ch_ * 4096), 16, 0, 0); } while (0)
-    pg8::f32x4 S0 = (pg8::f32x4){0.f, 0.f, 0.f, 0.f}, S1 = S0, S2 = S0, S3 = S0;
-    const unsigned mk0 = fq == 0 ? 0xffffffffu : 0u, mk1 = fq == 1 ? 0xffffffffu : 0u, mk2 = fq == 2 ? 0xffffffffu : 0u, mk3 = fq == 3 ? 0xffffffffu : 0u;
-    if (w >= 4) { SC_DMA(0); SC_DMA(1); asm volatile("s_waitcnt vmcnt(0)" ::: "memory"); }
-    __builtin_amdgcn_s_barrier(); asm volatile("" ::: "memory");
-    for (int blk = 0; blk < NBLK; ++blk) {
-        LAS unsigned char* buf = lds + (blk % 3) * SC_IMG;
-        LAS float* yb = ybase + (blk & 1) * SC_BLK * 64;
-        if (w < 4) {
-            const int aoff = 512 + (fr & 3) * 128 + 16 * fq;
-            v2u Ua, Ub_; unsigned va, vb_; bf16x8 A0a, A1a, A0b_, A1b_; pg8::f32x4 c0a, c1a, c0b_, c1b_;
-#define SC_LOAD(S, pi_) do { LAS unsigned char* nb_ = buf + (pi_) * SC_PSLOT; U##S = *(const LAS v2u*)(nb_ + lane * 8); v##S = *(const LAS unsigned*)(nb_ + 1024 + (16 * w + fr) * 4); \
-        A0##S = *(const LAS bf16x8*)(nb_ + aoff); A1##S = *(const LAS bf16x8*)(nb_ + aoff + 64); c0##S = *(const LAS pg8::f32x4*)(nb_ + 1280); c1##S = *(const LAS pg8::f32x4*)(nb_ + 1296); } while (0)
-#define SC_DO(S, pi_) do { \
-        v4u p0_, p1_; \
-        p0_.x = cvtpk_c(S0[0], S0[1]); p0_.y = cvtpk_c(S0[2], S0[3]); p0_.z = cvtpk_c(S1[0], S1[1]); p0_.w = cvtpk_c(S1[2], S1[3]); \
-        p1_.x = cvtpk_c(S2[0], S2[1]); p1_.y = cvtpk_c(S2[2], S2[3]); p1_.z = cvtpk_c(S3[0], S3[1]); p1_.w = cvtpk_c(S3[2], S3[3]); \
-        pg8::f32x4 ac_ = __builtin_amdgcn_mfma_f32_16x16x32_bf16(A0##S, __builtin_bit_cast(bf16x8, p0_), (pg8::f32x4){0.f, 0.f, 0.f, 0.f}, 0, 0, 0); \
-        ac_ = __builtin_amdgcn_mfma_f32_16x16x32_bf16(A1##S, __builtin_bit_cast(bf16x8, p1_), ac_, 0, 0, 0); \
-        const float va_ = bflo(v##S), vb2_ = bfhi(v##S); \
-        const float sa_a = ac_[0], sa_b = ac_[1] + c0##S[0] * va_ + c0##S[1] * sa_a; \
-        const float y_a = ac_[2] + c0##S[2] * va_ + c0##S[3] * sa_a, y_b = ac_[3] + c1##S[0] * va_ + c1##S[1] * sa_a + c1##S[2] * vb2_ + c1##S[3] * sa_b; \
-        yb[(2 * (pi_)) * 64 + 16 * w + fr] = y_a; yb[(2 * (pi_) + 1) * 64 + 16 * w + fr] = y_b; \
-        const unsigned q1_ = cvtpk_c(va_, sa_a), q2_ = cvtpk_c(vb2_, sa_b); \
-        const s16x4 ua_ = __builtin_bit_cast(s16x4, U##S); \
-        S0 = __builtin_amdgcn_mfma_f32_16x16x16bf16_1k(ua_, __builtin_bit_cast(s16x4, (v2u){q1_ & mk0, q2_ & mk0}), S0, 0, 0, 0); \
-        S1 = __builtin_amdgcn_mfma_f32_16x16x16bf16_1k(ua_, __builtin_bit_cast(s16x4, (v2u){q1_ & mk1, q2_ & mk1}), S1, 0, 0, 0); \
-        S2 = __builtin_amdgcn_mfma_f32_16x16x16bf16_1k(ua_, __builtin_bit_cast(s16x4, (v2u){q1_ & mk2, q2_ & mk2}), S2, 0, 0, 0); \
-        S3 = __builtin_amdgcn_mfma_f32_16x16x16bf16_1k(ua_, __builtin_bit_cast(s16x4, (v2u){q1_ & mk3, q2_ & mk3}), S3, 0, 0, 0); } while (0)
-            SC_LOAD(a, 0);
-            for (int pi = 0; pi < SC_NP; pi += 2) {
-                SC_LOAD(b_, pi + 1);
-                SC_DO(a, pi);
-                if (pi + 2 < SC_NP) SC_LOAD(a, pi + 2);
-                SC_DO(b_, pi + 1);
+    constexpr int NBLK = (TCTX + TSEQ) / 16, NR = NBLK / 4;
+    const bf16* LO = (const bf16*)(a.ws + WS_R1); const bf16* RK = (const bf16*)(a.ws + WS_RKVK); bf16* YS = (bf16*)(a.ws + WS_YS);
+    const pg8::f32x4 zero4 = (pg8::f32x4){0.f, 0.f, 0.f, 0.f};
+    v2u E4[4], A4[4]; v4u R0[4], R1[4];
+    float kav[4];
+    const int pw = w - 4;
+    LAS unsigned char* scr = lds + CS_SCR0 + (pw & 3) * CS_SCR;
+#define CS_LOAD(blk_) do { const int i0_ = (blk_) * 16 + 4 * fq; _Pragma("unroll") for (int i = 0; i < 4; ++i) { const int m_ = scan_row(i0_ + i, b, d); \
+        const bf16* lo_ = LO + (size_t)m_ * LOW + 1024 + d * 1024 + h * 64 + 4 * fr; E4[i] = *(const GAS v2u*)lo_; A4[i] = *(const GAS v2u*)(lo_ + 2048); \
+        const GAS v4u* rk_ = (const GAS v4u*)(RK + ((size_t)m_ * 16 + h) * 256 + 16 * fr); R0[i] = rk_[0]; R1[i] = rk_[1]; } } while (0)
+    if (w >= 4) {
+#pragma unroll
+        for (int c = 0; c < 4; ++c) kav[c] = a.in[I_KA][l * 1024 + h * 64 + 4 * fr + c];
+        CS_LOAD(pw);
+    }
+    pg8::f32x4 S0 = zero4, S1 = zero4, S2 = zero4, S3 = zero4;
+    for (int rr = 0; rr <= NR; ++rr) {
+        if (w >= 4) {
+            if (rr < NR) {
+                const int blk = 4 * rr + pw;
+                LAS unsigned char* slot = lds + (blk % CS_NSLOT) * CS_SLOT;
+                float Ef[4][4], af[4][4], Lin[4][4];
+#pragma unroll
+                for (int i = 0; i < 4; ++i) { Ef[i][0] = bflo(E4[i].x); Ef[i][1] = bfhi(E4[i].x); Ef[i][2] = bflo(E4[i].y); Ef[i][3] = bfhi(E4[i].y);
+                    af[i][0] = bflo(A4[i].x); af[i][1] = bfhi(A4[i].x); af[i][2] = bflo(A4[i].y); af[i][3] = bfhi(A4[i].y); }
+                float pre[4], L15[4], G15[4];
+#pragma unroll
+                for (int c = 0; c < 4; ++c) { float acc = 0.f;
+#pragma unroll
+                    for (int i = 0; i < 4; ++i) { acc += Ef[i][c]; Lin[i][c] = acc; }
+                    const float t1 = __shfl_up(acc, 16); float cum = acc + (fq >= 1 ? t1 : 0.f);
+                    const float t2 = __shfl_up(cum, 32); cum += (fq >= 2 ? t2 : 0.f);
+                    pre[c] = cum - acc; L15[c] = __shfl(cum, fr + 48); G15[c] = __builtin_amdgcn_exp2f(-L15[c]); }
+                float kkh[4][4], kdg[4][4], nbg[4][4]; unsigned vraw[4][4];
+                const int posb = ((fr >> 2) * 8 + (fr & 3) * 2) * 2;
+#pragma unroll
+                for (int i = 0; i < 4; ++i) {
+                    float kdh_[4], nbh_[4], rh_[4];
+#pragma unroll
+                    for (int c = 0; c < 4; ++c) {
+                        const unsigned rk_ = c == 0 ? R0[i].x : c == 1 ? R0[i].z : c == 2 ? R1[i].x : R1[i].z, vk_ = c == 0 ? R0[i].y : c == 1 ? R0[i].w : c == 2 ? R1[i].y : R1[i].w;
+                        const float r_ = bflo(rk_), k_ = bfhi(rk_), kk_ = bfhi(vk_), a_ = af[i][c];
+                        vraw[i][c] = vk_ & 0xffffu;
+                        const float Lf = pre[c] + Lin[i][c];
+                        const float eL = __builtin_amdgcn_exp2f(Lf), eN = __builtin_amdgcn_rcpf(eL), ekk = __builtin_amdgcn_exp2f(Ef[i][c] - Lf);
+                        const float kd = k_ * (1.f + (a_ - 1.f) * kav[c]);
+                        kdh_[c] = kd * eL; nbh_[c] = -(kk_ * a_ * eL); kkh[i][c] = kk_ * ekk; rh_[c] = r_ * eN;
+                        kdg[i][c] = kdh_[c] * G15[c]; nbg[i][c] = nbh_[c] * G15[c];
+                    }
+                    const int rb = (4 * fq + i) * CS_PITCH + posb;
+                    *(LAS unsigned*)(scr + CS_S_KK + rb) = cvtpk_c(kkh[i][0], kkh[i][1]); *(LAS unsigned*)(scr + CS_S_KK + rb + 64) = cvtpk_c(kkh[i][2], kkh[i][3]);
+                    *(LAS unsigned*)(scr + CS_S_KD + rb) = cvtpk_c(kdh_[0], kdh_[1]); *(LAS unsigned*)(scr + CS_S_KD + rb + 64) = cvtpk_c(kdh_[2], kdh_[3]);
+                    *(LAS unsigned*)(scr + CS_S_NB + rb) = cvtpk_c(nbh_[0], nbh_[1]); *(LAS unsigned*)(scr + CS_S_NB + rb + 64) = cvtpk_c(nbh_[2], nbh_[3]);
+                    *(LAS unsigned*)(slot + CS_OFF_RH + rb) = cvtpk_c(rh_[0], rh_[1]); *(LAS unsigned*)(slot + CS_OFF_RH + rb + 64) = cvtpk_c(rh_[2], rh_[3]);
+                }
+                if (rr + 1 < NR) CS_LOAD(blk + 4);
+#pragma unroll
+                for (int c = 0; c < 4; ++c) {
+                    *(LAS v4u*)(slot + CS_OFF_KB + c * 1024 + lane * 16) = (v4u){cvtpk_c(kdg[0][c], kdg[1][c]), cvtpk_c(kdg[2][c], kdg[3][c]), cvtpk_c(nbg[0][c], nbg[1][c]), cvtpk_c(nbg[2][c], nbg[3][c])};
+                    const int j = 4 * fr + c;
+                    *(LAS v2u*)(slot + CS_OFF_V + (((j >> 4) * 4 + fq) * 16 + (j & 15)) * 8) = (v2u){vraw[0][c] | (vraw[1][c] << 16), vraw[2][c] | (vraw[3][c] << 16)};
+                }
+                if (fq == 0) *(LAS pg8::f32x4*)(slot + CS_OFF_G + fr * 16) = (pg8::f32x4){G15[0], G15[1], G15[2], G15[3]};
+                asm volatile("s_waitcnt lgkmcnt(0)" ::: "memory");
+                const LAS unsigned char* fa = scr + fr * CS_PITCH + fq * 16; const LAS unsigned char* fh = slot + CS_OFF_RH + fr * CS_PITCH + fq * 16;
+                const bf16x8 KK0 = *(const LAS bf16x8*)(fa + CS_S_KK), KK1 = *(const LAS bf16x8*)(fa + CS_S_KK + 64), KD0 = *(const LAS bf16x8*)(fa + CS_S_KD), KD1 = *(const LAS bf16x8*)(fa + CS_S_KD + 64);
+                const bf16x8 NB0 = *(const LAS bf16x8*)(fa + CS_S_NB), NB1 = *(const LAS bf16x8*)(fa + CS_S_NB + 64), RH0 = *(const LAS bf16x8*)(fh), RH1 = *(const LAS bf16x8*)(fh + 64);
+                pg8::f32x4 dn1 = mfma32(NB1, KK1, mfma32(NB0, KK0, zero4));
+                pg8::f32x4 dmt = mfma32(KK1, KD1, mfma32(KK0, KD0, zero4));
+                pg8::f32x4 dq = mfma32(KD1, RH1, mfma32(KD0, RH0, zero4));
+                pg8::f32x4 dp = mfma32(NB1, RH1, mfma32(NB0, RH0, zero4));
+#pragma unroll
+                for (int i = 0; i < 4; ++i) { const int row = 4 * fq + i;
+                    dn1[i] = row < fr ? dn1[i] : 0.f; dmt[i] = fr < row ? dmt[i] : 0.f; dq[i] = row <= fr ? dq[i] : 0.f; dp[i] = row <= fr ? dp[i] : 0.f;
+                    *(LAS float*)(scr + CS_S_U + row * 64 + fr * 4) = dn1[i]; }
+                asm volatile("s_waitcnt lgkmcnt(0)" ::: "memory");
+                float Tc[16];
+#pragma unroll
+                for (int s = 0; s < 16; ++s) Tc[s] = (fr == s) ? 1.f : 0.f;
+                const LAS float* Up = (const LAS float*)(scr + CS_S_U);
+#pragma unroll
+                for (int s = 14; s >= 0; --s) {
+                    float acc0 = (fr == s) ? 1.f : 0.f, acc1 = 0.f;
+#pragma unroll
+                    for (int q4 = (s + 1) / 4; q4 < 4; ++q4) { const pg8::f32x4 uu = *(const LAS pg8::f32x4*)(Up + s * 16 + 4 * q4);
+#pragma unroll
+                        for (int e = 0; e < 4; ++e) { const int sp = 4 * q4 + e; if (sp > s) { if (e & 1) acc1 += uu[e] * Tc[sp]; else acc0 += uu[e] * Tc[sp]; } } }
+                    Tc[s] = acc0 + acc1;
+                }
+                pg8::f32x4 dt;
+#pragma unroll
+                for (int i = 0; i < 4; ++i) dt[i] = fq == 0 ? Tc[i] : fq == 1 ? Tc[4 + i] : fq == 2 ? Tc[8 + i] : Tc[12 + i];
+                const v2u DTb = pack4(dt);
+                pg8::f32x4 da1[4];
+#pragma unroll
+                for (int c = 0; c < 4; ++c) da1[c] = mfma16((v2u){cvtpk_c(kkh[0][c], kkh[1][c]), cvtpk_c(kkh[2][c], kkh[3][c])}, DTb, zero4);
+                const pg8::f32x4 dmt2 = mfma16(pack4(dmt), DTb, zero4);
+#pragma unroll
+                for (int hh = 0; hh < 2; ++hh)
+                    *(LAS v4u*)(slot + CS_OFF_A1 + hh * 1024 + lane * 16) = (v4u){cvtpk_c(da1[2 * hh][0], da1[2 * hh + 1][0]), cvtpk_c(da1[2 * hh][1], da1[2 * hh + 1][1]), cvtpk_c(da1[2 * hh][2], da1[2 * hh + 1][2]), cvtpk_c(da1[2 * hh][3], da1[2 * hh + 1][3])};
+                *(LAS v2u*)(slot + CS_OFF_MT + lane * 8) = pack4(dmt2); *(LAS v2u*)(slot + CS_OFF_Q + lane * 8) = pack4(dq); *(LAS v2u*)(slot + CS_OFF_P + lane * 8) = pack4(dp);
             }
-#undef SC_LOAD
-#undef SC_DO
-            { const LAS float* G = (const LAS float*)(buf + SC_GOFF) + 4 * fq;
-              S0 = S0 * *(const LAS pg8::f32x4*)(G); S1 = S1 * *(const LAS pg8::f32x4*)(G + 16); S2 = S2 * *(const LAS pg8::f32x4*)(G + 32); S3 = S3 * *(const LAS pg8::f32x4*)(G + 48); }
-            asm volatile("s_waitcnt lgkmcnt(0)" ::: "memory");
-        } else {
-            const int hw = w - 4;
-            if (blk + 2 < NBLK) SC_DMA(blk + 2);
-            if (blk > 0) { const LAS float* ypb = ybase + ((blk - 1) & 1) * SC_BLK * 64;
-                const int mp = scan_row((blk - 1) * SC_BLK, b, d), y0 = ((d * MT + mp) * 1024 + h * 64) * 2, ystep = (d ? -1 : 1) * 2048;
-#pragma unroll
-                for (int q = 0; q < 8; ++q) { const float yv = ypb[(8 * hw + q) * 64 + lane]; __builtin_amdgcn_raw_buffer_store_b16((unsigned short)(cvtpk_c(yv, 0.f) & 0xffffu), YSr, lane * 2, y0 + (8 * hw + q) * ystep, 0); } }
-            if (blk + 2 >= NBLK) asm volatile("s_waitcnt vmcnt(0) lgkmcnt(0)" ::: "memory"); else if (hw < 2) asm volatile("s_waitcnt vmcnt(14) lgkmcnt(0)" ::: "memory"); else asm volatile("s_waitcnt vmcnt(13) lgkmcnt(0)" ::: "memory");
+        } else if (rr >= 1) {
+#pragma nounroll
+            for (int q = 0; q < 4; ++q) {
+                const int blk = 4 * (rr - 1) + q;
+                const LAS unsigned char* slot = lds + (blk % CS_NSLOT) * CS_SLOT;
+                const bf16x8 A10 = *(const LAS bf16x8*)(slot + CS_OFF_A1 + lane * 16), A11 = *(const LAS bf16x8*)(slot + CS_OFF_A1 + 1024 + lane * 16);
+                const bf16x8 RH0 = *(const LAS bf16x8*)(slot + CS_OFF_RH + fr * CS_PITCH + fq * 16), RH1 = *(const LAS bf16x8*)(slot + CS_OFF_RH + fr * CS_PITCH + fq * 16 + 64);
+                const v2u MTo = *(const LAS v2u*)(slot + CS_OFF_MT + lane * 8), Qo = *(const LAS v2u*)(slot + CS_OFF_Q + lane * 8), Po = *(const LAS v2u*)(slot + CS_OFF_P + lane * 8);
+                const v2u Vo = *(const LAS v2u*)(slot + CS_OFF_V + (w * 64 + lane) * 8);
+                const bf16x8 KB0 = *(const LAS bf16x8*)(slot + CS_OFF_KB + lane * 16), KB1 = *(const LAS bf16x8*)(slot + CS_OFF_KB + 1024 + lane * 16), KB2 = *(const LAS bf16x8*)(slot + CS_OFF_KB + 2048 + lane * 16), KB3 = *(const LAS bf16x8*)(slot + CS_OFF_KB + 3072 + lane * 16);
+                pg8::f32x4 Gi[4];
+#pragma unroll
+                for (int i = 0; i < 4; ++i) Gi[i] = *(const LAS pg8::f32x4*)(slot + CS_OFF_G + (16 * fq + 4 * i) * 4);
+                const v4u bs0 = (v4u){cvtpk_c(S0[0], S1[0]), cvtpk_c(S0[1], S1[1]), cvtpk_c(S0[2], S1[2]), cvtpk_c(S0[3], S1[3])};
+                const v4u bs1 = (v4u){cvtpk_c(S2[0], S3[0]), cvtpk_c(S2[1], S3[1]), cvtpk_c(S2[2], S3[2]), cvtpk_c(S2[3], S3[3])};
+                const bf16x8 BS0 = __builtin_bit_cast(bf16x8, bs0), BS1 = __builtin_bit_cast(bf16x8, bs1);
+                const pg8::f32x4 c1 = mfma16(MTo, Vo, zero4);
+                const pg8::f32x4 sa = mfma32(A11, BS1, mfma32(A10, BS0, c1));
+                const v2u SAo = pack4(sa);
+                pg8::f32x4 y = mfma32(RH1, BS1, mfma32(RH0, BS0, zero4));
+                y = mfma16(Qo, Vo, y); y = mfma16(Po, SAo, y);
+                const bf16x8 BV = __builtin_bit_cast(bf16x8, (v4u){Vo.x, Vo.y, SAo.x, SAo.y});
+                pg8::f32x4 g0, g1, g2, g3;
+#pragma unroll
+                for (int i = 0; i < 4; ++i) { g0[i] = S0[i] * Gi[i][0]; g1[i] = S1[i] * Gi[i][1]; g2[i] = S2[i] * Gi[i][2]; g3[i] = S3[i] * Gi[i][3]; }
+                S0 = mfma32(KB0, BV, g0); S1 = mfma32(KB1, BV, g1); S2 = mfma32(KB2, BV, g2); S3 = mfma32(KB3, BV, g3);
+#pragma unroll
+                for (int i = 0; i < 4; ++i) { const int m_ = scan_row(blk * 16 + 4 * fq + i, b, d);
+                    YS[((size_t)d * MT + m_) * 1024 + h * 64 + 16 * w + fr] = (bf16)(cvtpk_c(y[i], 0.f) & 0xffffu); }
+            }
         }
-        __builtin_amdgcn_s_barrier(); asm volatile("" ::: "memory");
-    }
-#undef SC_DMA
-    if (w >= 4) { const int hw = w - 4; const LAS float* ypb = ybase + ((NBLK - 1) & 1) * SC_BLK * 64;
-        const int mp = scan_row((NBLK - 1) * SC_BLK, b, d), y0 = ((d * MT + mp) * 1024 + h * 64) * 2, ystep = (d ? -1 : 1) * 2048;
-#pragma unroll
-        for (int q = 0; q < 8; ++q) { const float yv = ypb[(8 * hw + q) * 64 + lane]; __builtin_amdgcn_raw_buffer_store_b16((unsigned short)(cvtpk_c(yv, 0.f) & 0xffffu), YSr, lane * 2, y0 + (8 * hw + q) * ystep, 0); } }
+        asm volatile("s_waitcnt lgkmcnt(0)" ::: "memory"); __builtin_amdgcn_s_barrier(); asm volatile("" ::: "memory");
+    }
+#undef CS_LOAD
     asm volatile("s_waitcnt vmcnt(0) lgkmcnt(0)" ::: "memory"); __syncthreads();
 }
 
@@ -1060,14 +1142,20 @@
     const bf16* LO = (const bf16*)(a.ws + WS_R1); const bf16* RK = (const bf16*)(a.ws + WS_RKVK); const bf16* YS = (const bf16*)(a.ws + WS_YS);
     bf16* YB = (bf16*)(a.ws + WS_Y3) + (size_t)MT * 1024;
     const float* ka = a.in[I_KA] + l * 1024; const float* rkw = a.in[I_RK] + l * 1024; const float* lng = a.in[I_LNG] + l * 1024; const float* lnb = a.in[I_LNB] + l * 1024;
-    for (int i = gt; i < nrows * 128; i += NGT) {
-        const int m = i >> 7, c0 = (i & 127) * 8;
-        const v4u ya = *(const GAS v4u*)(YS + (size_t)m * 1024 + c0), yb = *(const GAS v4u*)(YS + ((size_t)MT + m) * 1024 + c0);
-        const GAS v4u* rp = (const GAS v4u*)(RK + (size_t)m * 4096 + c0 * 4);
-        const v4u q0 = rp[0], q1 = rp[1], q2 = rp[2], q3 = rp[3];
-        const bf16* lo = LO + (size_t)m * LOW + c0;
-        const v4u gw_ = *(const GAS v4u*)lo, aw0 = *(const GAS v4u*)(lo + 3072), aw1 = *(const GAS v4u*)(lo + 4096);
-        const v4u pw = *(const GAS v4u*)(OJ + (size_t)m * 1024 + c0), ow = *(const GAS v4u*)(OJ + ((size_t)MT + m) * 1024 + c0);
+    for (int i = gt; i < nrows * 128; i += 2 * NGT) {
+        v4u L[2][11]; const bool two = i + NGT < nrows * 128;
+#pragma unroll
+        for (int s = 0; s < 2; ++s) if (s == 0 || two) { const int ii = i + s * NGT, m = ii >> 7, c0 = (ii & 127) * 8;
+            L[s][0] = *(const GAS v4u*)(YS + (size_t)m * 1024 + c0); L[s][1] = *(const GAS v4u*)(YS + ((size_t)MT + m) * 1024 + c0);
+            const GAS v4u* rp = (const GAS v4u*)(RK + (size_t)m * 4096 + c0 * 4);
+            L[s][2] = rp[0]; L[s][3] = rp[1]; L[s][4] = rp[2]; L[s][5] = rp[3];
+            const bf16* lo = LO + (size_t)m * LOW + c0;
+            L[s][6] = *(const GAS v4u*)lo; L[s][7] = *(const GAS v4u*)(lo + 3072); L[s][8] = *(const GAS v4u*)(lo + 4096);
+            L[s][9] = *(const GAS v4u*)(OJ + (size_t)m * 1024 + c0); L[s][10] = *(const GAS v4u*)(OJ + ((size_t)MT + m) * 1024 + c0); }
+#pragma unroll
+        for (int s = 0; s < 2; ++s) if (s == 0 || two) {
+        const int ii = i + s * NGT, m = ii >> 7, c0 = (ii & 127) * 8;
+        const v4u ya = L[s][0], yb = L[s][1], q0 = L[s][2], q1 = L[s][3], q2 = L[s][4], q3 = L[s][5], gw_ = L[s][6], aw0 = L[s][7], aw1 = L[s][8], pw = L[s][9], ow = L[s][10];
         float yA[8], yB[8], gv[8], a0v[8], a1v[8], pv[8], ov[8];
         unpack8(ya, yA); unpack8(yb, yB); unpack8(gw_, gv); unpack8(aw0, a0v); unpack8(aw1, a1v); unpack8(pw, pv); unpack8(ow, ov);
         float y[8]; float s1 = 0.f;
@@ -1108,6 +1196,7 @@
 #pragma unroll
           for (int e = 0; e < 8; ++e) d[e] = d[e] * rinv * subln[(c0 & 127) + e];
           *(GAS v4u*)(YC + (size_t)m * 1024 + c0) = pack8(d); }
+        }
     }
 }
 
@@ -1133,7 +1222,7 @@
         pg8::bf16_t* Hb = (pg8::bf16_t*)(ws + WS_R1);
         const float* xl0 = (l == 0) ? args.in[I_X] : XS; const float* xc0 = (l == 0) ? args.in[I_CTX] : XS + (size_t)NLAT * DM;
 
-        if (INL(0)) REPL(0) ph_norm(xl0, xc0, normg, mods, 0, (bf16*)XN, XS, l == 0 ? nullptr : PART, 16, MT, gw, NGW, lane);
+        if (INL(0)) REPL(0) ph_norm(xl0, xc0, normg, mods, 0, (bf16*)XN, XS, l == 0 ? nullptr : PART, 16, MT, gw, NGW, lane, (LAS float*)lds);
         SEAML(0);
         if (INL(1)) REPL(1) { pg8::Gemm g{XN, (const pg8::bf16_t*)(ws + WS_WF1 + (size_t)(l * 2 + 0) * SZ_WF1), MT, FF2, DM}; pg8::StaticOrder S; S.init(MT, FF2, G, bx);
             pg8::EpiSwiglu E{Hb, FF}; pg8::gemm_phase<pg8::EpiSwiglu, pg8::StaticOrder, true, true>(lds, g, S, E); }
@@ -1142,7 +1231,7 @@
             pg8::EpiResid E{xl0, (long)((xc0 - (size_t)NLAT * DM) - xl0), XS, 0L, mods + 2 * DM, NMOD * DM, 0.5f, NLAT / 256, TSEQ / 256, PART, NCTX};
             pg8::gemm_phase<pg8::EpiResid, pg8::SplitCtxOrder, true, true>(lds, g, S, E); }
         SEAML(2);
-        if (INL(3)) REPL(3) ph_norm(XS, XS + (size_t)NLAT * DM, normg + DM, mods, 3, (bf16*)XN, XS, PART, 16, MT, gw, NGW, lane);
+        if (INL(3)) REPL(3) ph_norm(XS, XS + (size_t)NLAT * DM, normg + DM, mods, 3, (bf16*)XN, XS, PART, 16, MT, gw, NGW, lane, (LAS float*)lds);
         SEAML(3);
         if (INL(4)) REPL(4) { pg8::Gemm g{XN, (const pg8::bf16_t*)(ws + WS_WIN + (size_t)l * SZ_WIN), MT, PROJP, DM}; pg8::ProjOrder S; S.init(last ? NLAT : MT, PROJP, G, bx); S.skip_ctx = last ? 1 : 0;
             pg8::EpiProj E{(pg8::bf16_t*)(ws + WS_P), PROJP, (pg8::bf16_t*)(ws + WS_ACT), (pg8::bf16_t*)(ws + WS_QK), args.in[I_QN] + l * 64, args.in[I_KN] + l * 64, (const float*)(ws + WS_ROPE), NLAT, TSEQ};
@@ -1152,24 +1241,41 @@
             pg8::EpiLora E{(pg8::bf16_t*)(ws + WS_R1), args.in[I_W0] + l * 2048, args.in[I_A0] + l * 2048}; pg8::gemm_phase<pg8::EpiLora, pg8::LoraOrder, true, true>(lds, g, S, E);
             ph_e1(args, l, gt, NGT); }
         SEAML(5);
-        if (INL(6)) REPL(6) ph_scanprep(args, l, gw, NGW, lane);
-        SEAML(6);
         if (INL(7)) REPL(7) {
             if (bx < 64) scan_unit(args, l, bx, lds, tid);
-            else { ph_attn(args, !last, (char*)lds_raw, bx - 64, G - 64); __syncthreads(); ph_gmlp(args, l, lds, tid, bx - 64, G - 64); }
+            else { int u0, ustep, uend, cu, gv, gn;
+                if (G == 256) { const int ax = bx & 7, ar = (bx - 64) >> 3, li = (ar - 16) * 8 + ax;
+                    u0 = 64 * ax + ar; ustep = 24; uend = 64 * ax + 64; cu = (!last && ar >= 16 && li < 32) ? li : -1;
+                    gv = li; gn = ar >= 16 ? 64 : 0; }
+                else { const int aw = G - 64, wi = bx - 64, light0 = 512 % aw, nl = aw - light0;
+                    u0 = wi; ustep = aw; uend = 512; cu = (!last && wi >= light0 && wi - light0 < 32) ? wi - light0 : -1;
+                    if (light0 == 0 || nl <= 0) { gv = wi; gn = aw; } else { gv = wi - light0; gn = wi >= light0 ? nl : 0; } }
+                ph_attn(args, (char*)lds_raw, u0, ustep, uend, cu); __syncthreads();
+                if (gn > 0) ph_gmlp(args, l, lds, tid, gv, gn); }
         }
         SEAML(7);
         if (INL(8)) REPL(8) ph_rwkv_out(args, l, last ? NLAT : MT, gt, NGT);
         SEAML(8);
-        if (INL(9)) REPL(9) { pg8::Gemm g{(const pg8::bf16_t*)(ws + WS_Y3), (const pg8::bf16_t*)(ws + WS_WBR + (size_t)l * SZ_WBR), 3 * MT, 3 * DM, 1024}; pg8::MergeOrder S{G, bx, MT / 256, last ? NLAT / 256 : MT / 256};
-            pg8::EpiMerge E{(const pg8::bf16_t*)(ws + WS_P) + P_GATE2, PROJP, args.in[I_BGATE] + (size_t)l * 3 * DM, (pg8::bf16_t*)(ws + WS_ZF), XN, MT / 256};
+        if (INL(9)) REPL(9) { pg8::Gemm g{(const pg8::bf16_t*)(ws + WS_Y3), (const pg8::bf16_t*)(ws + WS_WBR + (size_t)l * SZ_WBR), 3 * MT, 3 * DM, 1024}; pg8::MergeOrder S{G, bx, MT / 256, NLAT / 256, last ? 0 : (NCTX / 256) * 8 * 3};
+            pg8::EpiMerge E{(const pg8::bf16_t*)(ws + WS_P) + P_GATE2, PROJP, args.in[I_BGATE] + (size_t)l * 3 * DM, (pg8::bf16_t*)(ws + WS_ZF), XN, MT / 256, (pg8::bf16_t*)(ws + WS_IMG), -(long)NLAT};
             pg8::gemm_phase<pg8::EpiMerge, pg8::MergeOrder, true, true>(lds, g, S, E); }
         SEAML(9);
         if (INL(10)) REPL(10) { pg8::Gemm g{XN, (const pg8::bf16_t*)(ws + WS_WOUT + (size_t)l * SZ_WOUT), MT, DM, DM}; pg8::SplitCtxOrder S{G, vcu, NLAT / 256, last ? 0 : NCTX / 256, 8, DM / 64};
+            if (!last) { pg8::Unit uu;
+                for (int i = 0; S.next(i, uu); ++i) if (uu.kn != 0) {
+                    const int r0 = (uu.pm - NLAT / 256) * 256, k0 = uu.ks * 64, kw8 = uu.kn * 8;
+                    const bf16* ZP = (const bf16*)(ws + WS_IMG); bf16* Zc = (bf16*)XN + (size_t)NLAT * DM;
+                    for (int idx = tid; idx < 256 * kw8; idx += NTHR) { const int r = r0 + idx / kw8, k = k0 + (idx % kw8) * 8;
+                        const v4u q0 = *(const GAS v4u*)(ZP + (size_t)r * DM + k), q1 = *(const GAS v4u*)(ZP + ((size_t)NCTX + r) * DM + k), q2 = *(const GAS v4u*)(ZP + ((size_t)2 * NCTX + r) * DM + k);
+                        float f0[8], f1[8], f2[8]; unpack8(q0, f0); unpack8(q1, f1); unpack8(q2, f2);
+#pragma unroll
+                        for (int e = 0; e < 8; ++e) f0[e] = (f0[e] + f1[e]) + f2[e];
+                        *(GAS v4u*)(Zc + (size_t)r * DM + k) = pack8(f0); } }
+                asm volatile("s_waitcnt vmcnt(0)" ::: "memory"); __syncthreads(); }
             pg8::EpiResid E{XS, 0L, XS, 0L, mods + 5 * DM, NMOD * DM, 1.0f, NLAT / 256, TSEQ / 256, PART, NCTX};
             pg8::gemm_phase<pg8::EpiResid, pg8::SplitCtxOrder, true, true>(lds, g, S, E); }
         SEAML(10);
-        if (INL(11)) REPL(11) ph_norm(XS, XS + (size_t)NLAT * DM, normg + 2 * DM, mods, 6, (bf16*)XN, XS, PART, 8, last ? NLAT : MT, gw, NGW, lane);
+        if (INL(11)) REPL(11) ph_norm(XS, XS + (size_t)NLAT * DM, normg + 2 * DM, mods, 6, (bf16*)XN, XS, PART, 8, last ? NLAT : MT, gw, NGW, lane, (LAS float*)lds);
         SEAML(11);
         if (INL(12)) REPL(12) { pg8::Gemm g{XN, (const pg8::bf16_t*)(ws + WS_WF1 + (size_t)(l * 2 + 1) * SZ_WF1), MT, FF2, DM}; pg8::StaticOrder S; S.init(last ? NLAT : MT, FF2, G, bx);
             pg8::EpiSwiglu E{Hb, FF}; pg8::gemm_phase<pg8::EpiSwiglu, pg8::StaticOrder, true, true>(lds, g, S, E); }
@@ -1195,7 +1301,7 @@
     if (multi) bar = xcd_barrier_post((unsigned*)(ws + WS_CTL) + CW_BAR, MISC + 8);
 
     if ((ONLY_PH < 0 || ONLY_PH == 100) && IN(0)) REPL(16) {
-        ph_ada(args, 0, lds, tid, vcu, G); __syncthreads(); ph_ada(args, 1, lds, tid, vcu, G); __syncthreads(); ph_weights(args, 0, lds, tid, vcu, G); ph_weights(args, 1, lds, tid, vcu, G); ph_small(args, tid, vcu, G); }
+        ph_ada(args, lds, tid, vcu, G); __syncthreads(); ph_weights(args, 0, lds, tid, vcu, G); ph_weights(args, 1, lds, tid, vcu, G); ph_small(args, tid, vcu, G); }
     SEAM(0);
 
     layer_body<0>(args, lds, lds_raw, ws, bar, lo, hi, tid, lane, G, bx, vcu, gw, NGW, gt, NGT);
```
